# Kernel optimization log

Hardware: AMD Instinct MI355X
Metric: run time of the kernel (lower is better)

The kernel has to match this reference:

```python
"""One trunk layer (DEPTH layers in general) of a hybrid diffusion / flow-matching backbone, run for two request groups that share the same weights.

Per layer (post-norm DeepNorm, adaLN modulation, parallel gated branches):
  (shift, scale, gate) = SiLU(cond) @ w_ada + b_ada          cond = c (latent tokens) or c_ctx (context tokens)
  h = LN(x) * (1 + scale) + shift
  single combined projection h @ w_in -> [MLA q latent | MLA kv latent | decoupled rotary key |
                                         MLA gate path | S5 input | S5 gate path | merge gate A | merge gate B]
  branch A: multi-head latent attention (low-rank q / kv, decoupled rotary key, 2-D axial rotary on latent tokens)
            times SiLU(gate path A)
  branch B: bidirectional S5 (MIMO complex-diagonal SSM, ZOH, associative scan, one scan per direction) + D skip,
            GELU + GLU, times SiLU(gate path B)
  merged = sigmoid(gA) * (A @ w_pa) + sigmoid(gB) * (B @ w_pb);   y = gate * (merged @ w_o)
  x <- LN(ALPHA * x + y) * ln_g + ln_b
Context tokens read only context tokens; latent tokens read all context keys + all latent keys in one softmax,
and each latent S5 scan starts from its direction's final context state.

Inputs:
  x_prompt (BATCH, SEQ, D_MODEL), x_sample (DEC_BATCH, DEC_SEQ, D_MODEL)
  cache_ckv (DEC_BATCH, DEPTH, PAST_LEN, KV_LORA)        normalised compressed kv latent of context tokens
  cache_kpe (DEC_BATCH, DEPTH, PAST_LEN, ROPE_DIM)       decoupled key of context tokens (no position)
  state_s5_re / state_s5_im (DEC_BATCH, DEPTH, N_DIR, S5_GROUPS, S5_STATE)  final context scan states
  c (DEC_BATCH, D_MODEL), c_ctx (D_MODEL,), then weights.
Output tuple (y_prompt, y_sample, new_cache_ckv, new_cache_kpe, new_state_s5_re, new_state_s5_im):
  y_prompt (BATCH, SEQ, D_MODEL), y_sample (DEC_BATCH, DEC_SEQ, D_MODEL),
  new_cache_ckv (BATCH, DEPTH, SEQ, KV_LORA), new_cache_kpe (BATCH, DEPTH, SEQ, ROPE_DIM),
  new_state_s5_re / new_state_s5_im (BATCH, DEPTH, N_DIR, S5_GROUPS, S5_STATE).
"""
import math
import jax, jax.numpy as jnp
from jax import lax
import numpy as np

D_MODEL = 4096
BATCH = 16
SEQ = 256
DEPTH = 1
DEC_BATCH = 2
DEC_SEQ = 1024
PAST_LEN = 512

GRID_W = 64
N_HEADS = 16
NOPE_DIM = 128
ROPE_DIM = 64
V_DIM = 128
QK_DIM = NOPE_DIM + ROPE_DIM
Q_LORA = D_MODEL // 4
KV_LORA = D_MODEL // 8
MLA_W = N_HEADS * V_DIM
ROPE_BASE = 10000.0
AXIS_PAIRS = ROPE_DIM // 4
Q_BLOCK = 128
S5_W = D_MODEL // 2
S5_GROUP_CH = 16
S5_GROUPS = S5_W // S5_GROUP_CH
S5_STATE = 64
N_DIR = 2
ALPHA = (2.0 * DEPTH) ** 0.25
BETA = (8.0 * DEPTH) ** -0.25
LN_EPS = 1e-6
IN_SEGMENTS = (Q_LORA, KV_LORA, ROPE_DIM, MLA_W, S5_W, S5_W, D_MODEL, D_MODEL)
IN_COLS = sum(IN_SEGMENTS)


def _split_points():
    return [int(v) for v in np.cumsum(IN_SEGMENTS)[:-1]]


def _layernorm(x):
    xf = x.astype(jnp.float32)
    mu = jnp.mean(xf, axis=-1, keepdims=True)
    var = jnp.mean(jnp.square(xf - mu), axis=-1, keepdims=True)
    return ((xf - mu) * lax.rsqrt(var + LN_EPS)).astype(x.dtype)


def _rmsnorm(x, g):
    xf = x.astype(jnp.float32)
    y = xf * lax.rsqrt(jnp.mean(jnp.square(xf), axis=-1, keepdims=True) + LN_EPS)
    return y.astype(x.dtype) * g


def _axial_tables(n_tokens):
    rows = n_tokens // GRID_W
    t = jnp.arange(rows * GRID_W)
    row = (t // GRID_W).astype(jnp.float32)
    col = (t % GRID_W).astype(jnp.float32)
    inv = jnp.power(ROPE_BASE, -jnp.arange(AXIS_PAIRS, dtype=jnp.float32) / AXIS_PAIRS)
    ang_r = row[:, None] * inv[None, :]
    ang_c = col[:, None] * inv[None, :]
    return (jnp.cos(ang_r), jnp.sin(ang_r), jnp.cos(ang_c), jnp.sin(ang_c))


def _rot_half(x, cos, sin):
    x1, x2 = jnp.split(x, 2, axis=-1)
    return jnp.concatenate([x1 * cos - x2 * sin, x2 * cos + x1 * sin], axis=-1)


def _axial_rope(x, tabs):
    cr, sr, cc, sc = [t.astype(x.dtype) for t in tabs]
    xr, xc = jnp.split(x, 2, axis=-1)
    return jnp.concatenate([_rot_half(xr, cr, sr), _rot_half(xc, cc, sc)], axis=-1)


def _mla_attend(q_nope, q_pe, k_nope, k_pe, v):
    B, Lq = q_nope.shape[0], q_nope.shape[1]
    nb = Lq // Q_BLOCK
    scale = QK_DIM ** -0.5

    def block(args):
        qn, qp = args
        s = jnp.einsum("bqhd,bkhd->bhqk", qn, k_nope) + jnp.einsum("bqhr,bkr->bhqk", qp, k_pe)
        p = jax.nn.softmax(s.astype(jnp.float32) * scale, axis=-1).astype(v.dtype)
        return jnp.einsum("bhqk,bkhd->bqhd", p, v)

    qn_b = q_nope.reshape(B, nb, Q_BLOCK, N_HEADS, NOPE_DIM).swapaxes(0, 1)
    qp_b = q_pe.reshape(B, nb, Q_BLOCK, N_HEADS, ROPE_DIM).swapaxes(0, 1)
    out = lax.map(block, (qn_b, qp_b))
    return out.swapaxes(0, 1).reshape(B, Lq, N_HEADS * V_DIM)


def _s5_discretize(a_re, a_im, log_dt, b_re, b_im):
    a_re = a_re.astype(jnp.float32)
    a_im = a_im.astype(jnp.float32)
    dt = jnp.exp(log_dt.astype(jnp.float32))[:, None]
    mag = jnp.exp(dt * a_re)
    ab_re = mag * jnp.cos(dt * a_im)
    ab_im = mag * jnp.sin(dt * a_im)
    den = jnp.square(a_re) + jnp.square(a_im)
    p_re = ab_re - 1.0
    q_re = (p_re * a_re + ab_im * a_im) / den
    q_im = (ab_im * a_re - p_re * a_im) / den
    b_re = b_re.astype(jnp.float32)
    b_im = b_im.astype(jnp.float32)
    bb_re = q_re[..., None] * b_re - q_im[..., None] * b_im
    bb_im = q_re[..., None] * b_im + q_im[..., None] * b_re
    return ab_re, ab_im, bb_re, bb_im


def _affine_combine(e1, e2):
    a1r, a1i, b1r, b1i = e1
    a2r, a2i, b2r, b2i = e2
    return (a2r * a1r - a2i * a1i, a2r * a1i + a2i * a1r,
            a2r * b1r - a2i * b1i + b2r, a2r * b1i + a2i * b1r + b2i)


def _s5_scan(u, h0, ab_re, ab_im, bb_re, bb_im, c_re, c_im, reverse):
    bu_re = jnp.einsum("blgc,gnc->blgn", u, bb_re)
    bu_im = jnp.einsum("blgc,gnc->blgn", u, bb_im)
    a_re = jnp.broadcast_to(ab_re, bu_re.shape)
    a_im = jnp.broadcast_to(ab_im, bu_im.shape)
    pa_re, pa_im, x_re, x_im = lax.associative_scan(
        _affine_combine, (a_re, a_im, bu_re, bu_im), reverse=reverse, axis=1)
    if h0 is None:
        idx = 0 if reverse else -1
        final = (x_re[:, idx], x_im[:, idx])
    else:
        h_re = h0[0][:, None]
        h_im = h0[1][:, None]
        x_re, x_im = (x_re + pa_re * h_re - pa_im * h_im,
                      x_im + pa_re * h_im + pa_im * h_re)
        final = None
    y = (jnp.einsum("blgn,gcn->blgc", x_re, c_re)
         - jnp.einsum("blgn,gcn->blgc", x_im, c_im))
    return y, final


def _s5_branch(u, h0, a_re, a_im, log_dt, b_re, b_im, c_re, c_im, d_skip, w_glu, b_glu):
    B, L, W = u.shape
    uf = u.astype(jnp.float32)
    ug = uf.reshape(B, L, S5_GROUPS, S5_GROUP_CH)
    y = d_skip.astype(jnp.float32) * uf
    fin_re, fin_im = [], []
    for d in range(N_DIR):
        ab_re, ab_im, bb_re, bb_im = _s5_discretize(a_re[d], a_im[d], log_dt[d], b_re[d], b_im[d])
        h0_d = None if h0 is None else (h0[0][:, d].astype(jnp.float32), h0[1][:, d].astype(jnp.float32))
        y_d, fin = _s5_scan(ug, h0_d, ab_re, ab_im, bb_re, bb_im,
                            c_re[d].astype(jnp.float32), c_im[d].astype(jnp.float32), reverse=(d == 1))
        y = y + y_d.reshape(B, L, W)
        if fin is not None:
            fin_re.append(fin[0])
            fin_im.append(fin[1])
    y = jax.nn.gelu(y).astype(u.dtype)
    y = y * jax.nn.sigmoid(y @ w_glu + b_glu)
    if h0 is None:
        return y, (jnp.stack(fin_re, axis=1).astype(u.dtype), jnp.stack(fin_im, axis=1).astype(u.dtype))
    return y, None


def _layer(x, cond, ctx, w_ada, b_ada, w_in, g_qn, w_uq, g_kvn, w_ukv,
           s5_a_re, s5_a_im, s5_log_dt, s5_b_re, s5_b_im, s5_c_re, s5_c_im, s5_d,
           w_glu, b_glu, w_pa, w_pb, w_o, ln_g, ln_b):
    B, L, _ = x.shape
    mod = (jax.nn.silu(cond) @ w_ada + b_ada).reshape(-1, 1, 3 * D_MODEL)
    shift, scale, gate = jnp.split(mod, 3, axis=-1)
    h = _layernorm(x) * (1.0 + scale) + shift
    proj = h @ w_in
    cq, ckv_raw, kpe, za, ub, zb, ga, gb = jnp.split(proj, _split_points(), axis=-1)
    ckv = _rmsnorm(ckv_raw, g_kvn)
    q = (_rmsnorm(cq, g_qn) @ w_uq).reshape(B, L, N_HEADS, QK_DIM)
    q_nope, q_pe = q[..., :NOPE_DIM], q[..., NOPE_DIM:]
    kv = (ckv @ w_ukv).reshape(B, L, N_HEADS, NOPE_DIM + V_DIM)
    k_nope, v = kv[..., :NOPE_DIM], kv[..., NOPE_DIM:]
    s5_params = (s5_a_re, s5_a_im, s5_log_dt, s5_b_re, s5_b_im, s5_c_re, s5_c_im, s5_d, w_glu, b_glu)
    if ctx is None:
        attn = _mla_attend(q_nope, q_pe, k_nope, kpe, v)
        s5_y, s5_fin = _s5_branch(ub, None, *s5_params)
        new_state = (ckv, kpe, s5_fin[0], s5_fin[1])
    else:
        c_ckv, c_kpe, s_re, s_im = ctx
        tabs = _axial_tables(L)
        q_pe = _axial_rope(q_pe, [t[:, None, :] for t in tabs])
        k_pe = _axial_rope(kpe, tabs)
        P = c_ckv.shape[1]
        ckv_up = (c_ckv @ w_ukv).reshape(B, P, N_HEADS, NOPE_DIM + V_DIM)
        k_all = jnp.concatenate([k_nope, ckv_up[..., :NOPE_DIM]], axis=1)
        v_all = jnp.concatenate([v, ckv_up[..., NOPE_DIM:]], axis=1)
        kpe_all = jnp.concatenate([k_pe, c_kpe], axis=1)
        attn = _mla_attend(q_nope, q_pe, k_all, kpe_all, v_all)
        s5_y, _ = _s5_branch(ub, (s_re, s_im), *s5_params)
        new_state = None
    branch_a = attn * jax.nn.silu(za)
    branch_b = s5_y * jax.nn.silu(zb)
    merged = jax.nn.sigmoid(ga) * (branch_a @ w_pa) + jax.nn.sigmoid(gb) * (branch_b @ w_pb)
    y = gate * (merged @ w_o)
    x = _layernorm(ALPHA * x + y) * ln_g + ln_b
    return x, new_state


def setup_inputs(seed: int = 0) -> dict:
    key = jax.random.key(seed)
    ks = jax.random.split(key, 32)
    f32 = jnp.float32

    def nrm(k, shape, s):
        return jax.random.normal(k, shape, f32) * s

    n_idx = jnp.arange(S5_STATE, dtype=f32)
    return {
        "x_prompt": nrm(ks[0], (BATCH, SEQ, D_MODEL), 1.0),
        "x_sample": nrm(ks[1], (DEC_BATCH, DEC_SEQ, D_MODEL), 1.0),
        "cache_ckv": nrm(ks[2], (DEC_BATCH, DEPTH, PAST_LEN, KV_LORA), 1.0),
        "cache_kpe": nrm(ks[3], (DEC_BATCH, DEPTH, PAST_LEN, ROPE_DIM), 1.0),
        "state_s5_re": nrm(ks[4], (DEC_BATCH, DEPTH, N_DIR, S5_GROUPS, S5_STATE), 0.3),
        "state_s5_im": nrm(ks[5], (DEC_BATCH, DEPTH, N_DIR, S5_GROUPS, S5_STATE), 0.3),
        "c": nrm(ks[6], (DEC_BATCH, D_MODEL), 1.0),
        "c_ctx": nrm(ks[7], (D_MODEL,), 1.0),
        "w_ada": nrm(ks[8], (DEPTH, D_MODEL, 3 * D_MODEL), 0.5 * D_MODEL ** -0.5),
        "b_ada": nrm(ks[9], (DEPTH, 3 * D_MODEL), 0.02),
        "w_in": nrm(ks[10], (DEPTH, D_MODEL, IN_COLS), D_MODEL ** -0.5),
        "g_qn": 1.0 + nrm(ks[11], (DEPTH, Q_LORA), 0.02),
        "w_uq": nrm(ks[12], (DEPTH, Q_LORA, N_HEADS * QK_DIM), Q_LORA ** -0.5),
        "g_kvn": 1.0 + nrm(ks[13], (DEPTH, KV_LORA), 0.02),
        "w_ukv": nrm(ks[14], (DEPTH, KV_LORA, N_HEADS * (NOPE_DIM + V_DIM)), KV_LORA ** -0.5),
        "s5_a_re": -0.5 + nrm(ks[15], (DEPTH, N_DIR, S5_GROUPS, S5_STATE), 0.01),
        "s5_a_im": math.pi * n_idx + nrm(ks[16], (DEPTH, N_DIR, S5_GROUPS, S5_STATE), 0.01),
        "s5_log_dt": jax.random.uniform(ks[17], (DEPTH, N_DIR, S5_GROUPS), f32,
                                        math.log(1e-3), math.log(1e-1)),
        "s5_b_re": nrm(ks[18], (DEPTH, N_DIR, S5_GROUPS, S5_STATE, S5_GROUP_CH), (2.0 * S5_GROUP_CH) ** -0.5),
        "s5_b_im": nrm(ks[19], (DEPTH, N_DIR, S5_GROUPS, S5_STATE, S5_GROUP_CH), (2.0 * S5_GROUP_CH) ** -0.5),
        "s5_c_re": nrm(ks[20], (DEPTH, N_DIR, S5_GROUPS, S5_GROUP_CH, S5_STATE), (2.0 * S5_STATE) ** -0.5),
        "s5_c_im": nrm(ks[21], (DEPTH, N_DIR, S5_GROUPS, S5_GROUP_CH, S5_STATE), (2.0 * S5_STATE) ** -0.5),
        "s5_d": nrm(ks[22], (DEPTH, S5_W), 1.0),
        "w_glu": nrm(ks[23], (DEPTH, S5_W, S5_W), S5_W ** -0.5),
        "b_glu": nrm(ks[24], (DEPTH, S5_W), 0.02),
        "w_pa": nrm(ks[25], (DEPTH, MLA_W, D_MODEL), BETA * MLA_W ** -0.5),
        "w_pb": nrm(ks[26], (DEPTH, S5_W, D_MODEL), BETA * S5_W ** -0.5),
        "w_o": nrm(ks[27], (DEPTH, D_MODEL, D_MODEL), BETA * D_MODEL ** -0.5),
        "ln_g": 1.0 + nrm(ks[28], (DEPTH, D_MODEL), 0.02),
        "ln_b": nrm(ks[29], (DEPTH, D_MODEL), 0.02),
    }


def reference(x_prompt, x_sample, cache_ckv, cache_kpe, state_s5_re, state_s5_im, c, c_ctx,
              w_ada, b_ada, w_in, g_qn, w_uq, g_kvn, w_ukv,
              s5_a_re, s5_a_im, s5_log_dt, s5_b_re, s5_b_im, s5_c_re, s5_c_im, s5_d,
              w_glu, b_glu, w_pa, w_pb, w_o, ln_g, ln_b):
    weights = (w_ada, b_ada, w_in, g_qn, w_uq, g_kvn, w_ukv,
               s5_a_re, s5_a_im, s5_log_dt, s5_b_re, s5_b_im, s5_c_re, s5_c_im, s5_d,
               w_glu, b_glu, w_pa, w_pb, w_o, ln_g, ln_b)
    yp = x_prompt
    ys = x_sample
    ckv_l, kpe_l, sre_l, sim_l = [], [], [], []
    for l in range(DEPTH):
        lw = [w[l] for w in weights]
        yp, st = _layer(yp, c_ctx, None, *lw)
        ckv_l.append(st[0])
        kpe_l.append(st[1])
        sre_l.append(st[2])
        sim_l.append(st[3])
        ctx = (cache_ckv[:, l], cache_kpe[:, l], state_s5_re[:, l], state_s5_im[:, l])
        ys, _ = _layer(ys, c, ctx, *lw)
    new_cache_ckv = jnp.stack(ckv_l, axis=1)
    new_cache_kpe = jnp.stack(kpe_l, axis=1)
    new_state_s5_re = jnp.stack(sre_l, axis=1)
    new_state_s5_im = jnp.stack(sim_l, axis=1)
    return (yp, ys, new_cache_ckv, new_cache_kpe, new_state_s5_re, new_state_s5_im)
```

## Files before the change

kernel.hip:

```cpp
#include <hip/hip_runtime.h>
#include <hip/hip_cooperative_groups.h>
#include <cstdio>
#include <cstdint>
namespace cg = cooperative_groups;
namespace pg8 {
#define PG8_LAS __attribute__((address_space(3)))
typedef unsigned short bf16_t;
typedef short bf16x8 __attribute__((ext_vector_type(8)));
typedef float f32x4 __attribute__((ext_vector_type(4)));
typedef unsigned u32x4 __attribute__((ext_vector_type(4)));
constexpr int BM = 256, BK = 64, HALF = 128, HTB = HALF * BK * 2  , STAGE_BYTES = 8 * HTB, NXCD = 8, WGM = 8;

__host__ __device__ __forceinline__ int lds_byte(int r, int c) { const int st = (r >> 4) * 2 + (c >> 5), rr = r & 15, cc = c & 31, ob = rr * 64 + cc * 2; return st * 1024 + (ob ^ (((ob >> 9) & 1) << 5)); }
__host__ __device__ __forceinline__ void stage_rc(int b, int& R, int& C) { const int st = b / 1024, sb = b % 1024, swz = sb ^ (((sb >> 9) & 1) << 5); R = (st >> 1) * 16 + swz / 64; C = (st & 1) * 32 + (swz % 64) / 2; }
__host__ __device__ __forceinline__ int perm32(int rho) { const int n = rho >> 4, i = rho & 15; return 8 * (i >> 2) + 4 * n + (i & 3); }

struct Unit { int pm, pn; };
struct Gemm { const bf16_t* A; const bf16_t* Bt; int M, N, K; };

struct StaticOrder {
    int nM, nN, nwg, G, c;
    __host__ __device__ void init(int M, int N, int G_, int c_) { nM = M / BM; nN = N / BM; nwg = nM * nN; G = G_; c = c_; }
    __host__ __device__ bool next(int i, Unit& u) const {
        const long L = (long)i * G + c; if (L >= nwg) return false;
        int wgid = (int)L; { const int q = nwg / NXCD, r = nwg % NXCD, xcd = wgid % NXCD, off = wgid / NXCD; wgid = (xcd < r ? xcd * (q + 1) : r * (q + 1) + (xcd - r) * q) + off; }
        const int nig = WGM * nN, gid = wgid / nig, fm = gid * WGM, gsz = (nM - fm) < WGM ? (nM - fm) : WGM;
        u.pm = fm + ((wgid % nig) % gsz); u.pn = (wgid % nig) / gsz; return true;
    }
    __device__ __forceinline__ void a_ready(const Unit&) const {}
    __device__ __forceinline__ void done(const Unit&) const {}
};

__device__ __forceinline__ unsigned cvt_pk_bf16(float lo, float hi) { unsigned r; asm volatile("v_cvt_pk_bf16_f32 %0, %1, %2" : "=v"(r) : "v"(lo), "v"(hi)); return r; }
typedef float f32x2 __attribute__((ext_vector_type(2)));
typedef int i32x8 __attribute__((ext_vector_type(8)));
typedef int i32x4v __attribute__((ext_vector_type(4)));
__device__ __forceinline__ i32x8 cat8(bf16x8 lo, bf16x8 hi) { const i32x4v a = __builtin_bit_cast(i32x4v, lo), b = __builtin_bit_cast(i32x4v, hi); return __builtin_shufflevector(a, b, 0, 1, 2, 3, 4, 5, 6, 7); }
template <class Epi, class Sched, bool ALIGN_EPI = false, bool SP2 = false, bool FP8 = false>
__device__ __forceinline__ void gemm_phase(PG8_LAS unsigned char* lds, const Gemm g, const Sched& S, const Epi& E) {
    int tid_ = threadIdx.x; asm volatile("" : "+v"(tid_));
    const int tid = tid_, wid = __builtin_amdgcn_readfirstlane(tid >> 6), lane = tid & 63, wr = wid >> 2, wc = wid & 3, fr = lane & 15, fq = lane >> 4;
    const int K = g.K, nt = K / BK;
    unsigned voffA[2], voffB[2];
#pragma unroll
    for (int i = 0; i < 2; ++i) { int R, C; stage_rc(tid * 16 + i * 8192, R, C); const int Rb = Epi::PERM ? ((R & ~31) + perm32(R & 31)) : R;
        voffA[i] = (unsigned)(R * K + C) * 2u; voffB[i] = (unsigned)(Rb * K + C) * 2u; }
    const size_t kstep = (size_t)(BK * 2);
    const size_t hstep = (size_t)HALF * K * 2;
    const size_t tstep = 2 * hstep;
    const unsigned ldsw = (unsigned)wid * 1024u;
    const int aoff = lds_byte(wr * 64 + fr, fq * 8), boff = lds_byte(wc * 32 + fr, fq * 8);
#define PG8_SA(b, h) (((b) * 2 + (h)) * HTB)
#define PG8_SB(b, h) ((4 + (b) * 2 + (h)) * HTB)
#define PG8_STAGE(bufoff, gbase, voff) do { _Pragma("unroll") for (int _i = 0; _i < 2; ++_i) \
        __builtin_amdgcn_global_load_lds((const unsigned*)((const char*)(gbase) + (voff)[_i]), (PG8_LAS unsigned*)(lds + (bufoff) + ldsw + _i * 8192), 16, 0, 0); } while (0)
#define PG8_LDA(dst, b, h) do { if constexpr (FP8) { _Pragma("unroll") for (int m = 0; m < 4; ++m) dst##8[m] = cat8(*(const PG8_LAS bf16x8*)(lds + PG8_SA(b, h) + aoff + m * 2048), *(const PG8_LAS bf16x8*)(lds + PG8_SA(b, h) + aoff + m * 2048 + 1024)); } \
        else { _Pragma("unroll") for (int m = 0; m < 4; ++m) _Pragma("unroll") for (int k = 0; k < 2; ++k) dst[m][k] = *(const PG8_LAS bf16x8*)(lds + PG8_SA(b, h) + aoff + m * 2048 + k * 1024); } } while (0)
#define PG8_LDB(dst, b, h) do { if constexpr (FP8) { _Pragma("unroll") for (int n = 0; n < 2; ++n) dst##8[n] = cat8(*(const PG8_LAS bf16x8*)(lds + PG8_SB(b, h) + boff + n * 2048), *(const PG8_LAS bf16x8*)(lds + PG8_SB(b, h) + boff + n * 2048 + 1024)); } \
        else { _Pragma("unroll") for (int n = 0; n < 2; ++n) _Pragma("unroll") for (int k = 0; k < 2; ++k) dst[n][k] = *(const PG8_LAS bf16x8*)(lds + PG8_SB(b, h) + boff + n * 2048 + k * 1024); } } while (0)
#define PG8_MMA(ai, bj, At, Bt) do { __builtin_amdgcn_s_setprio(1); \
        if constexpr (FP8) { _Pragma("unroll") for (int m = 0; m < 4; ++m) _Pragma("unroll") for (int n = 0; n < 2; ++n) \
            asm volatile("v_mfma_f32_16x16x128_f8f6f4 %0, %1, %2, %0" : "+v"(acc[ai][bj][m][n]) : "v"(Bt##8[n]), "v"(At##8[m])); } \
        else { _Pragma("unroll") for (int m = 0; m < 4; ++m) _Pragma("unroll") for (int n = 0; n < 2; ++n) _Pragma("unroll") for (int k = 0; k < 2; ++k) \
            acc[ai][bj][m][n] = __builtin_amdgcn_mfma_f32_16x16x32_bf16(Bt[n][k], At[m][k], acc[ai][bj][m][n], 0, 0, 0); } \
        __builtin_amdgcn_s_setprio(0); } while (0)
#define PG8_WAIT_V(n) asm volatile("s_waitcnt vmcnt(" #n ")" ::: "memory")
#define PG8_WAIT_L(n) asm volatile("s_waitcnt lgkmcnt(" #n ")" ::: "memory")
#define PG8_BAR __builtin_amdgcn_s_barrier()
#define PG8_SCHED __builtin_amdgcn_sched_barrier(0)
    Unit cur, nxt; int ui = 0;
    if (!S.next(0, cur)) return;
    f32x4 acc[2][2][4][2];
#pragma unroll
    for (int a = 0; a < 2; ++a)
#pragma unroll
        for (int b = 0; b < 2; ++b)
#pragma unroll
            for (int m = 0; m < 4; ++m)
#pragma unroll
                for (int n = 0; n < 2; ++n) acc[a][b][m][n] = (f32x4){0.f, 0.f, 0.f, 0.f};
    bf16x8 At[4][2], B0[2][2], B1[2][2];
    i32x8 At8[4], B08[2], B18[2];
    const char* cA = (const char*)g.A + (size_t)cur.pm * tstep; const char* cB = (const char*)g.Bt + (size_t)cur.pn * tstep;
    S.a_ready(cur);
    if constexpr (SP2) {
        PG8_STAGE(PG8_SB(0, 0), cB, voffB); PG8_STAGE(PG8_SB(0, 1), cB + hstep, voffB); PG8_STAGE(PG8_SA(0, 0), cA, voffA); PG8_STAGE(PG8_SA(0, 1), cA + hstep, voffA);
        if (wr == 1) PG8_BAR;
        PG8_WAIT_V(2); PG8_BAR;
        PG8_STAGE(PG8_SB(1, 0), cB + kstep, voffB); PG8_STAGE(PG8_SA(1, 0), cA + kstep, voffA); PG8_STAGE(PG8_SB(1, 1), cB + hstep + kstep, voffB);
        PG8_WAIT_V(6); PG8_BAR;
    } else {
        PG8_STAGE(PG8_SB(0, 0), cB, voffB); PG8_STAGE(PG8_SA(0, 0), cA, voffA); PG8_STAGE(PG8_SB(0, 1), cB + hstep, voffB); PG8_STAGE(PG8_SA(0, 1), cA + hstep, voffA);
        if (wr == 1) PG8_BAR;
        PG8_WAIT_V(4); PG8_BAR;
        PG8_STAGE(PG8_SB(1, 0), cB + kstep, voffB); PG8_STAGE(PG8_SA(1, 0), cA + kstep, voffA); PG8_STAGE(PG8_SB(1, 1), cB + hstep + kstep, voffB);
        PG8_WAIT_V(6); PG8_BAR;
    }
    for (;;) {
        const bool has_next = S.next(ui + 1, nxt);
        const char* nA = has_next ? (const char*)g.A + (size_t)nxt.pm * tstep : cA; const char* nB = has_next ? (const char*)g.Bt + (size_t)nxt.pn * tstep : cB;
        for (int t = 0; t < nt; t += 2) {
            const bool last = (t == nt - 2);
            if constexpr (Epi::HAS_MID) { if (t == (nt >> 1)) { if constexpr (FP8) asm volatile("s_nop 7\n\ts_nop 7\n\ts_nop 7" ::: "memory"); E.mid(acc, cur, wr, wc, fr, fq); } }
            const char* a1 = cA + (size_t)(t + 1) * kstep;
            const char* a2 = last ? nA : cA + (size_t)(t + 2) * kstep; const char* b2 = last ? nB : cB + (size_t)(t + 2) * kstep;
            const char* a3 = a2 + kstep; const char* b3 = b2 + kstep;
            if (last && has_next) S.a_ready(nxt);
            if constexpr (SP2) {
            PG8_LDB(B0, 0, 0); PG8_LDB(B1, 0, 1); PG8_SCHED; PG8_LDA(At, 0, 0); PG8_STAGE(PG8_SA(1, 1), a1 + hstep, voffA);
            PG8_WAIT_V(8); PG8_WAIT_L(0); PG8_BAR; PG8_MMA(0, 0, At, B0); PG8_MMA(0, 1, At, B1); PG8_BAR; PG8_SCHED;
            PG8_LDA(At, 0, 1); PG8_STAGE(PG8_SB(0, 0), b2, voffB); PG8_STAGE(PG8_SB(0, 1), b2 + hstep, voffB); PG8_STAGE(PG8_SA(0, 0), a2, voffA);
            PG8_WAIT_V(8); PG8_WAIT_L(0); PG8_BAR; PG8_MMA(1, 0, At, B0); PG8_MMA(1, 1, At, B1); PG8_BAR; PG8_SCHED;
            PG8_LDB(B0, 1, 0); PG8_LDB(B1, 1, 1); PG8_SCHED; PG8_LDA(At, 1, 0); PG8_STAGE(PG8_SA(0, 1), a2 + hstep, voffA);
            PG8_WAIT_V(8); PG8_WAIT_L(0); PG8_BAR; PG8_MMA(0, 0, At, B0); PG8_MMA(0, 1, At, B1); PG8_BAR; PG8_SCHED;
            PG8_LDA(At, 1, 1); PG8_STAGE(PG8_SB(1, 0), b3, voffB); PG8_STAGE(PG8_SB(1, 1), b3 + hstep, voffB); PG8_STAGE(PG8_SA(1, 0), a3, voffA);
            PG8_WAIT_V(8); PG8_WAIT_L(0); PG8_BAR; PG8_MMA(1, 0, At, B0); PG8_MMA(1, 1, At, B1); PG8_BAR; PG8_SCHED;
            } else {
            PG8_LDB(B0, 0, 0); PG8_SCHED; PG8_LDA(At, 0, 0); PG8_STAGE(PG8_SA(1, 1), a1 + hstep, voffA);
            PG8_WAIT_L(8); PG8_BAR; PG8_WAIT_L(0); PG8_MMA(0, 0, At, B0); PG8_BAR; PG8_SCHED;
            PG8_LDB(B1, 0, 1); PG8_STAGE(PG8_SB(0, 0), b2, voffB);
            PG8_BAR; PG8_WAIT_L(0); PG8_MMA(0, 1, At, B1); PG8_BAR;
            PG8_LDA(At, 0, 1); PG8_STAGE(PG8_SA(0, 0), a2, voffA);
            PG8_BAR; PG8_WAIT_L(0); PG8_MMA(1, 0, At, B0); PG8_BAR; PG8_SCHED;
            PG8_STAGE(PG8_SB(0, 1), b2 + hstep, voffB);
            PG8_WAIT_V(6); PG8_BAR; PG8_MMA(1, 1, At, B1); PG8_BAR;
            PG8_LDB(B0, 1, 0); PG8_SCHED; PG8_LDA(At, 1, 0); PG8_STAGE(PG8_SA(0, 1), a2 + hstep, voffA);
            PG8_WAIT_L(8); PG8_BAR; PG8_WAIT_L(0); PG8_MMA(0, 0, At, B0); PG8_BAR; PG8_SCHED;
            PG8_LDB(B1, 1, 1); PG8_STAGE(PG8_SB(1, 0), b3, voffB);
            PG8_BAR; PG8_WAIT_L(0); PG8_MMA(0, 1, At, B1); PG8_BAR;
            PG8_LDA(At, 1, 1); PG8_STAGE(PG8_SA(1, 0), a3, voffA);
            PG8_BAR; PG8_WAIT_L(0); PG8_MMA(1, 0, At, B0); PG8_BAR; PG8_SCHED;
            PG8_STAGE(PG8_SB(1, 1), b3 + hstep, voffB);
            PG8_WAIT_V(6); PG8_BAR; PG8_MMA(1, 1, At, B1); PG8_BAR;
            }
        }
        if constexpr (ALIGN_EPI) { if (wr == 0) PG8_BAR; }
        if constexpr (FP8) asm volatile("s_nop 7\n\ts_nop 7\n\ts_nop 7" ::: "memory");
        if constexpr (!Epi::AFTER_DRAIN) { E(acc, cur, wr, wc, fr, fq); S.done(cur); }
        if (!has_next) break;
#pragma unroll
        for (int a = 0; a < 2; ++a)
#pragma unroll
            for (int b = 0; b < 2; ++b)
#pragma unroll
                for (int m = 0; m < 4; ++m)
#pragma unroll
                    for (int n = 0; n < 2; ++n) acc[a][b][m][n] = (f32x4){0.f, 0.f, 0.f, 0.f};
        cur = nxt; cA = nA; cB = nB; ++ui;
        if constexpr (ALIGN_EPI) { if (wr == 1) PG8_BAR; }
    }
    PG8_WAIT_V(0);
    if constexpr (!ALIGN_EPI) { if (wr == 0) PG8_BAR; }
    PG8_BAR;
    if constexpr (Epi::AFTER_DRAIN) { E.fused(acc, cur, wr, wc, fr, fq, lds, wid, lane); S.done(cur); }
#undef PG8_SA
#undef PG8_SB
#undef PG8_STAGE
#undef PG8_LDA
#undef PG8_LDB
#undef PG8_MMA
#undef PG8_WAIT_V
#undef PG8_WAIT_L
#undef PG8_BAR
#undef PG8_SCHED
}
}

#define LAS __attribute__((address_space(3)))
typedef unsigned short bf16;
typedef float f32x4 __attribute__((ext_vector_type(4)));
typedef unsigned u32x4 __attribute__((ext_vector_type(4)));
typedef unsigned u32x2 __attribute__((ext_vector_type(2)));
typedef short bf16x8 __attribute__((ext_vector_type(8)));
using pg8::cvt_pk_bf16;

constexpr int NWAVES = 8, NTHR = 512;
constexpr int DM = 4096, NP = 4096, NS = 2048, MT = 6144, NKV = 7168;
constexpr int QL = 1024, KVL = 512, RD = 64, MLAW = 2048, S5W = 2048;
constexpr int INC = 15936, INP = 16128;
constexpr float LN_EPS = 1e-6f;
constexpr float ALPHA = 1.189207115002721f;

constexpr size_t MiB = 1u << 20;
constexpr size_t WS_CTL = 0, CTL_ZERO_BYTES = 64 * 1024;
constexpr size_t WS_MODP = 1 * MiB;
constexpr size_t WS_MOD = WS_MODP + 768 * 1024;
constexpr size_t WS_WIN8 = 2 * MiB;
constexpr size_t WS_WINB = 66 * MiB;
constexpr size_t WS_WUQ8 = 88 * MiB;
constexpr size_t WS_WK8 = 91 * MiB;
constexpr size_t WS_WV8 = 92 * MiB;
constexpr size_t WS_WGLU8 = 93 * MiB;
constexpr size_t WS_WPAB8 = 97 * MiB;
constexpr size_t WS_WO8 = 113 * MiB;
constexpr size_t WS_H8 = 130 * MiB;
constexpr size_t WS_H = 154 * MiB;
constexpr size_t WS_CQ = 186 * MiB;
constexpr size_t WS_CKVR = 210 * MiB;
constexpr size_t WS_KPE = 222 * MiB;
constexpr size_t WS_UB = 224 * MiB;
constexpr size_t WS_SZA = 272 * MiB;
constexpr size_t WS_SZB = 296 * MiB;
constexpr size_t WS_SGA = 320 * MiB;
constexpr size_t WS_SGB = 368 * MiB;
constexpr size_t WS_CQN8 = 416 * MiB;
constexpr size_t WS_CKV8 = 422 * MiB;
constexpr size_t WS_KPEB = 426 * MiB;
constexpr size_t WS_Q = 428 * MiB;
constexpr size_t WS_KN = 464 * MiB;
constexpr size_t WS_VT = 492 * MiB;
constexpr size_t WS_YS5 = 520 * MiB;
constexpr size_t WS_Y5 = 616 * MiB;
constexpr size_t WS_Y58 = 640 * MiB;
constexpr size_t WS_AB8 = 652 * MiB;
constexpr size_t WS_MG8 = 676 * MiB;
constexpr size_t WS_END = 700 * MiB;
constexpr float S_WIN = 64.f, S_WUQ = 32.f, S_WKV = 16.f, S_WGLU = 32.f, S_WP = 64.f, S_WO = 64.f, S_Y5 = 4.f, S_AB = 4.f, S_MG = 16.f;

constexpr size_t O_Y = 0, O_CKV = (size_t)MT * DM, O_KPE = O_CKV + (size_t)NP * KVL, O_SRE = O_KPE + (size_t)NP * RD, O_SIM = O_SRE + 16 * 2 * 128 * 64;

constexpr int LDS_BYTES = 147456;
#ifndef PHASE_MASK
#define PHASE_MASK 0x1ff
#endif

#define LDS_WAIT() asm volatile("s_waitcnt lgkmcnt(0)" ::: "memory")
#define VM_WAIT() asm volatile("s_waitcnt vmcnt(0)" ::: "memory")

__device__ __forceinline__ unsigned f2bf(float f) { unsigned u = __builtin_bit_cast(unsigned, f); return (u + 0x7fffu + ((u >> 16) & 1u)) >> 16; }
__device__ __forceinline__ float bf2f(unsigned b) { return __builtin_bit_cast(float, b << 16); }
__device__ __forceinline__ float bflo(unsigned w) { return __builtin_bit_cast(float, w << 16); }
__device__ __forceinline__ float bfhi(unsigned w) { return __builtin_bit_cast(float, w & 0xffff0000u); }
__device__ __forceinline__ float clamp8(float x) { return __builtin_amdgcn_fmed3f(x, -448.0f, 448.0f); }
__device__ __forceinline__ unsigned pk_fp8x4(float a, float b, float c, float d) {
    int r = __builtin_amdgcn_cvt_pk_fp8_f32(clamp8(a), clamp8(b), 0, false); r = __builtin_amdgcn_cvt_pk_fp8_f32(clamp8(c), clamp8(d), r, true); return (unsigned)r; }
__device__ __forceinline__ float fast_rcp(float x) { return __builtin_amdgcn_rcpf(x); }
__device__ __forceinline__ float sigmoidf_(float x) { return fast_rcp(1.0f + __expf(-x)); }
__device__ __forceinline__ float siluf_(float x) { return x * sigmoidf_(x); }
__device__ __forceinline__ float gelu_tanh(float x) {
    const float z = 0.7978845608028654f * (x + 0.044715f * x * x * x);
    const float t = 1.0f - 2.0f * fast_rcp(__expf(2.0f * z) + 1.0f);
    return 0.5f * x * (1.0f + t);
}
__device__ __forceinline__ float wave_sum(float v) {
#pragma unroll
    for (int o = 1; o < 64; o <<= 1) v += __shfl_xor(v, o);
    return v;
}
__device__ __forceinline__ void sincos_acc(float x, float& s, float& c) {
    const float k = rintf(x * 0.15915494309189535f);
    float r = fmaf(-k, 6.2831854820251465f, x);
    r = fmaf(-k, -1.7484555e-7f, r);
    float sgn = 1.0f;
    if (r > 1.5707963267948966f) { r = 3.14159274101257324f - r; r += -8.742278e-8f; sgn = -1.0f; }
    else if (r < -1.5707963267948966f) { r = -3.14159274101257324f - r; r -= -8.742278e-8f; sgn = -1.0f; }
    const float r2 = r * r;
    float ps = 1.0f / 6227020800.0f;
    ps = fmaf(ps, r2, -1.0f / 39916800.0f); ps = fmaf(ps, r2, 1.0f / 362880.0f); ps = fmaf(ps, r2, -1.0f / 5040.0f);
    ps = fmaf(ps, r2, 1.0f / 120.0f); ps = fmaf(ps, r2, -1.0f / 6.0f);
    s = fmaf(ps * r2, r, r);
    float pc = -1.0f / 87178291200.0f;
    pc = fmaf(pc, r2, 1.0f / 479001600.0f); pc = fmaf(pc, r2, -1.0f / 3628800.0f); pc = fmaf(pc, r2, 1.0f / 40320.0f);
    pc = fmaf(pc, r2, -1.0f / 720.0f); pc = fmaf(pc, r2, 1.0f / 24.0f); pc = fmaf(pc, r2, -0.5f);
    c = sgn * fmaf(pc, r2, 1.0f);
}
__device__ __forceinline__ float rope_inv(int i) { return exp2f(-(float)i * (13.287712379549449f / 16.0f)); }

__device__ __forceinline__ void p0_tile(const float* __restrict__ W, int ldw, int k0, int n0, unsigned char* W8, bf16* WB, float sc, int ldk, int drow0, int koff, LAS float* scr, int lane) {
    const int n4 = lane & 15, kq = lane >> 4;
    f32x4 v[16];
#pragma unroll
    for (int i = 0; i < 16; ++i) v[i] = *(const f32x4*)(W + (size_t)(k0 + 4 * i + kq) * ldw + n0 + 4 * n4);
#pragma unroll
    for (int i = 0; i < 16; ++i) { const int kk = 4 * i + kq;
        scr[(4 * n4 + 0) * 65 + kk] = v[i].x; scr[(4 * n4 + 1) * 65 + kk] = v[i].y; scr[(4 * n4 + 2) * 65 + kk] = v[i].z; scr[(4 * n4 + 3) * 65 + kk] = v[i].w; }
    LDS_WAIT();
    const int c = lane & 7;
#pragma unroll
    for (int j = 0; j < 8; ++j) { const int n = (lane >> 3) + 8 * j; const LAS float* s = scr + n * 65 + 8 * c;
        const float a0 = s[0], a1 = s[1], a2 = s[2], a3 = s[3], a4 = s[4], a5 = s[5], a6 = s[6], a7 = s[7];
        u32x2 q; q.x = pk_fp8x4(a0 * sc, a1 * sc, a2 * sc, a3 * sc); q.y = pk_fp8x4(a4 * sc, a5 * sc, a6 * sc, a7 * sc);
        *(u32x2*)(W8 + (size_t)(drow0 + n) * ldk + koff + k0 + 8 * c) = q;
        if (WB) { u32x4 o; o.x = cvt_pk_bf16(a0, a1); o.y = cvt_pk_bf16(a2, a3); o.z = cvt_pk_bf16(a4, a5); o.w = cvt_pk_bf16(a6, a7);
            *(u32x4*)(WB + (size_t)(drow0 + n) * ldk + koff + k0 + 8 * c) = o; } }
    LDS_WAIT();
}

struct EpiIn {
    static constexpr bool PERM = true, AFTER_DRAIN = false, HAS_MID = false;
    float* cq; float* ckvr; float* kpe; float* ub; bf16* sza; bf16* szb; bf16* sga; bf16* sgb; int pm_off, pn_off; float sc;
    __device__ __forceinline__ void operator()(const f32x4 (&acc)[2][2][4][2], const pg8::Unit& u, int wr, int wc, int fr, int fq) const {
        const int pn = u.pn + pn_off;
        int mode, ld, cb, ncol = 256; float* fp = nullptr; bf16* bp = nullptr;
        if (pn < 2) { mode = 0; fp = ckvr; ld = KVL; cb = pn * 256; }
        else if (pn < 3) { mode = 0; fp = kpe; ld = RD; cb = 0; ncol = 64; }
        else if (pn < 11) { mode = 0; fp = ub; ld = S5W; cb = (pn - 3) * 256; }
        else if (pn < 15) { mode = 0; fp = cq; ld = QL; cb = (pn - 11) * 256; }
        else if (pn < 23) { mode = 1; bp = sza; ld = MLAW; cb = (pn - 15) * 256; }
        else if (pn < 31) { mode = 1; bp = szb; ld = S5W; cb = (pn - 23) * 256; }
        else if (pn < 47) { mode = 2; bp = sga; ld = DM; cb = (pn - 31) * 256; }
        else { mode = 2; bp = sgb; ld = DM; cb = (pn - 47) * 256; }
        int zero_; asm volatile("v_mov_b32 %0, 0" : "=v"(zero_));
        const int row0 = (u.pm + pm_off) * 256 + wr * 64 + fr + zero_, c0 = wc * 32 + 8 * fq;
#pragma unroll
        for (int ai = 0; ai < 2; ++ai)
#pragma unroll
            for (int m = 0; m < 4; ++m) { const size_t row = (size_t)(row0 + ai * 128 + m * 16);
#pragma unroll
                for (int bj = 0; bj < 2; ++bj) { const int c = bj * 128 + c0; const f32x4 v0 = acc[ai][bj][m][0] * sc, v1 = acc[ai][bj][m][1] * sc;
                    if (mode == 0) { if (c < ncol) { float* p = fp + row * ld + cb + c; *(f32x4*)p = v0; *(f32x4*)(p + 4) = v1; } }
                    else { float a[8] = {v0[0], v0[1], v0[2], v0[3], v1[0], v1[1], v1[2], v1[3]};
#pragma unroll
                        for (int e = 0; e < 8; ++e) { const float sg = sigmoidf_(a[e]); a[e] = (mode == 1) ? a[e] * sg : sg; }
                        u32x4 w; w.x = cvt_pk_bf16(a[0], a[1]); w.y = cvt_pk_bf16(a[2], a[3]); w.z = cvt_pk_bf16(a[4], a[5]); w.w = cvt_pk_bf16(a[6], a[7]);
                        *(u32x4*)(bp + row * ld + cb + c) = w; } } }
    }
};
struct EpiStore {
    static constexpr bool PERM = true, AFTER_DRAIN = false, HAS_MID = false;
    bf16* O; int ldc; float sc;
    __device__ __forceinline__ void operator()(const f32x4 (&acc)[2][2][4][2], const pg8::Unit& u, int wr, int wc, int fr, int fq) const {
        int zero_; asm volatile("v_mov_b32 %0, 0" : "=v"(zero_));
        const int row0 = u.pm * 256 + wr * 64 + fr + zero_, c0 = u.pn * 256 + wc * 32 + 8 * fq;
#pragma unroll
        for (int ai = 0; ai < 2; ++ai)
#pragma unroll
            for (int m = 0; m < 4; ++m) { bf16* rp = O + (size_t)(row0 + ai * 128 + m * 16) * ldc + c0;
#pragma unroll
                for (int bj = 0; bj < 2; ++bj) { const f32x4 v0 = acc[ai][bj][m][0] * sc, v1 = acc[ai][bj][m][1] * sc;
                    u32x4 w; w.x = cvt_pk_bf16(v0[0], v0[1]); w.y = cvt_pk_bf16(v0[2], v0[3]); w.z = cvt_pk_bf16(v1[0], v1[1]); w.w = cvt_pk_bf16(v1[2], v1[3]);
                    *(u32x4*)(rp + bj * 128) = w; } }
    }
};
struct EpiGlu {
    static constexpr bool PERM = true, AFTER_DRAIN = false, HAS_MID = false;
    const bf16* y5; const bf16* szb; const float* bglu; unsigned char* ab8; float sc;
    __device__ __forceinline__ void operator()(const f32x4 (&acc)[2][2][4][2], const pg8::Unit& u, int wr, int wc, int fr, int fq) const {
        int zero_; asm volatile("v_mov_b32 %0, 0" : "=v"(zero_));
        const int row0 = u.pm * 256 + wr * 64 + fr + zero_, c0 = u.pn * 256 + wc * 32 + 8 * fq;
#pragma unroll
        for (int bj = 0; bj < 2; ++bj) { const int c = c0 + bj * 128; const f32x4 b0 = *(const f32x4*)(bglu + c), b1 = *(const f32x4*)(bglu + c + 4);
#pragma unroll
            for (int ai = 0; ai < 2; ++ai)
#pragma unroll
                for (int m = 0; m < 4; ++m) { const size_t row = (size_t)(row0 + ai * 128 + m * 16);
                    const u32x4 yv = *(const u32x4*)(y5 + row * S5W + c), zv = *(const u32x4*)(szb + row * S5W + c);
                    const f32x4 v0 = acc[ai][bj][m][0] * sc + b0, v1 = acc[ai][bj][m][1] * sc + b1;
                    float r[8];
                    r[0] = bflo(yv.x) * sigmoidf_(v0[0]) * bflo(zv.x); r[1] = bfhi(yv.x) * sigmoidf_(v0[1]) * bfhi(zv.x);
                    r[2] = bflo(yv.y) * sigmoidf_(v0[2]) * bflo(zv.y); r[3] = bfhi(yv.y) * sigmoidf_(v0[3]) * bfhi(zv.y);
                    r[4] = bflo(yv.z) * sigmoidf_(v1[0]) * bflo(zv.z); r[5] = bfhi(yv.z) * sigmoidf_(v1[1]) * bfhi(zv.z);
                    r[6] = bflo(yv.w) * sigmoidf_(v1[2]) * bflo(zv.w); r[7] = bfhi(yv.w) * sigmoidf_(v1[3]) * bfhi(zv.w);
                    u32x2 w; w.x = pk_fp8x4(r[0] * S_AB, r[1] * S_AB, r[2] * S_AB, r[3] * S_AB); w.y = pk_fp8x4(r[4] * S_AB, r[5] * S_AB, r[6] * S_AB, r[7] * S_AB);
                    *(u32x2*)(ab8 + row * DM + MLAW + c) = w; } }
    }
};
struct EpiMerge {
    static constexpr bool PERM = true, AFTER_DRAIN = false, HAS_MID = true;
    const bf16* sga; const bf16* sgb; unsigned char* mg8; float sc;
    __device__ __forceinline__ void mid(f32x4 (&acc)[2][2][4][2], const pg8::Unit& u, int wr, int wc, int fr, int fq) const {
        int zero_; asm volatile("v_mov_b32 %0, 0" : "=v"(zero_));
        const int row0 = u.pm * 256 + wr * 64 + fr + zero_, c0 = u.pn * 256 + wc * 32 + 8 * fq;
#pragma unroll
        for (int ai = 0; ai < 2; ++ai)
#pragma unroll
            for (int m = 0; m < 4; ++m) { const size_t row = (size_t)(row0 + ai * 128 + m * 16);
#pragma unroll
                for (int bj = 0; bj < 2; ++bj) { const int c = c0 + bj * 128;
                    const u32x4 av = *(const u32x4*)(sga + row * DM + c), bv = *(const u32x4*)(sgb + row * DM + c);
                    f32x4 r0, r1;
                    r0[0] = bflo(av.x) * fast_rcp(bflo(bv.x)); r0[1] = bfhi(av.x) * fast_rcp(bfhi(bv.x)); r0[2] = bflo(av.y) * fast_rcp(bflo(bv.y)); r0[3] = bfhi(av.y) * fast_rcp(bfhi(bv.y));
                    r1[0] = bflo(av.z) * fast_rcp(bflo(bv.z)); r1[1] = bfhi(av.z) * fast_rcp(bfhi(bv.z)); r1[2] = bflo(av.w) * fast_rcp(bflo(bv.w)); r1[3] = bfhi(av.w) * fast_rcp(bfhi(bv.w));
                    acc[ai][bj][m][0] = acc[ai][bj][m][0] * r0; acc[ai][bj][m][1] = acc[ai][bj][m][1] * r1; }
                asm volatile("" ::: "memory"); }
    }
    __device__ __forceinline__ void operator()(const f32x4 (&acc)[2][2][4][2], const pg8::Unit& u, int wr, int wc, int fr, int fq) const {
        int zero_; asm volatile("v_mov_b32 %0, 0" : "=v"(zero_));
        const int row0 = u.pm * 256 + wr * 64 + fr + zero_, c0 = u.pn * 256 + wc * 32 + 8 * fq;
#pragma unroll
        for (int ai = 0; ai < 2; ++ai)
#pragma unroll
            for (int m = 0; m < 4; ++m) { const size_t row = (size_t)(row0 + ai * 128 + m * 16);
#pragma unroll
                for (int bj = 0; bj < 2; ++bj) { const int c = c0 + bj * 128; const f32x4 v0 = acc[ai][bj][m][0] * sc, v1 = acc[ai][bj][m][1] * sc;
                    const u32x4 bv = *(const u32x4*)(sgb + row * DM + c);
                    u32x2 w; w.x = pk_fp8x4(v0[0] * bflo(bv.x), v0[1] * bfhi(bv.x), v0[2] * bflo(bv.y), v0[3] * bfhi(bv.y));
                    w.y = pk_fp8x4(v1[0] * bflo(bv.z), v1[1] * bfhi(bv.z), v1[2] * bflo(bv.w), v1[3] * bfhi(bv.w));
                    *(u32x2*)(mg8 + row * DM + c) = w; } }
    }
};
struct EpiOut {
    static constexpr bool PERM = true, AFTER_DRAIN = false, HAS_MID = false;
    const float* xp; const float* xs; const float* gate; float* out; float sc;
    __device__ __forceinline__ void operator()(const f32x4 (&acc)[2][2][4][2], const pg8::Unit& u, int wr, int wc, int fr, int fq) const {
        const int rt = u.pm * 256; const int cond = rt < NP ? 0 : (rt < NP + 1024 ? 1 : 2);
        const float* xb = rt < NP ? xp : xs - (size_t)NP * DM;
        int zero_; asm volatile("v_mov_b32 %0, 0" : "=v"(zero_));
        const int row0 = rt + wr * 64 + fr + zero_, c0 = u.pn * 256 + wc * 32 + 8 * fq;
#pragma unroll
        for (int bj = 0; bj < 2; ++bj) { const int c = c0 + bj * 128; const f32x4 g0 = *(const f32x4*)(gate + cond * DM + c) * sc, g1 = *(const f32x4*)(gate + cond * DM + c + 4) * sc;
#pragma unroll
            for (int ai = 0; ai < 2; ++ai)
#pragma unroll
                for (int m = 0; m < 4; ++m) { const size_t off = (size_t)(row0 + ai * 128 + m * 16) * DM + c;
                    const f32x4 x0 = *(const f32x4*)(xb + off), x1 = *(const f32x4*)(xb + off + 4);
                    *(f32x4*)(out + off) = x0 * ALPHA + g0 * acc[ai][bj][m][0]; *(f32x4*)(out + off + 4) = x1 * ALPHA + g1 * acc[ai][bj][m][1]; } }
    }
};

constexpr int S5_WLDS = 10240 + 4352 + 1024;
__device__ __forceinline__ void s5_task(const float* ub, float* ys, int row0, int L, int g, int d,
                                        const float* __restrict__ a_re, const float* __restrict__ a_im, const float* __restrict__ log_dt,
                                        const float* __restrict__ b_re, const float* __restrict__ b_im, const float* __restrict__ c_re, const float* __restrict__ c_im,
                                        const float* h0re, const float* h0im, float* fre, float* fim, LAS unsigned char* wl, int lane) {
    LAS float* BuS = (LAS float*)wl; LAS unsigned char* Xs = wl + 10240; LAS float* par = (LAS float*)(wl + 10240 + 4352);
    const int fr = lane & 15, fq = lane >> 4;
    const int pg = d * 128 + g;
    float abr, abi;
    {
        const float ar = a_re[pg * 64 + lane], ai = a_im[pg * 64 + lane], dt = __expf(log_dt[pg]);
        const float mag = __expf(dt * ar); float sn, cs; sincos_acc(dt * ai, sn, cs);
        abr = mag * cs; abi = mag * sn;
        const float den = ar * ar + ai * ai, pr = abr - 1.0f;
        const float qr = (pr * ar + abi * ai) / den, qi = (abi * ar - pr * ai) / den;
        par[lane] = qr; par[64 + lane] = qi;
    }
    LDS_WAIT();
    bf16x8 Bre[4], Bim[4];
#pragma unroll
    for (int nb = 0; nb < 4; ++nb) { const int n = 16 * nb + fr; const float qr = par[n], qi = par[64 + n];
        const float* br = b_re + ((size_t)pg * 64 + n) * 16 + 8 * (fq & 1); const float* bi = b_im + ((size_t)pg * 64 + n) * 16 + 8 * (fq & 1);
        const f32x4 r0 = *(const f32x4*)br, r1 = *(const f32x4*)(br + 4), i0 = *(const f32x4*)bi, i1 = *(const f32x4*)(bi + 4);
        const f32x4 e0 = r0 * qr - i0 * qi, e1 = r1 * qr - i1 * qi, f0 = i0 * qr + r0 * qi, f1 = i1 * qr + r1 * qi;
        u32x4 wr_, wi_; wr_.x = cvt_pk_bf16(e0[0], e0[1]); wr_.y = cvt_pk_bf16(e0[2], e0[3]); wr_.z = cvt_pk_bf16(e1[0], e1[1]); wr_.w = cvt_pk_bf16(e1[2], e1[3]);
        wi_.x = cvt_pk_bf16(f0[0], f0[1]); wi_.y = cvt_pk_bf16(f0[2], f0[3]); wi_.z = cvt_pk_bf16(f1[0], f1[1]); wi_.w = cvt_pk_bf16(f1[2], f1[3]);
        Bre[nb] = __builtin_bit_cast(bf16x8, wr_); Bim[nb] = __builtin_bit_cast(bf16x8, wi_); }
    bf16x8 Cf[4];
#pragma unroll
    for (int ks = 0; ks < 4; ++ks) { const float* cp = ((ks < 2) ? c_re : c_im) + ((size_t)pg * 16 + fr) * 64 + 32 * (ks & 1) + 8 * fq; const float sg = (ks < 2) ? 1.0f : -1.0f;
        const f32x4 v0 = *(const f32x4*)cp * sg, v1 = *(const f32x4*)(cp + 4) * sg;
        u32x4 w; w.x = cvt_pk_bf16(v0[0], v0[1]); w.y = cvt_pk_bf16(v0[2], v0[3]); w.z = cvt_pk_bf16(v1[0], v1[1]); w.w = cvt_pk_bf16(v1[2], v1[3]);
        Cf[ks] = __builtin_bit_cast(bf16x8, w); }
    float xr = 0.f, xi = 0.f;
    if (h0re) { xr = h0re[lane]; xi = h0im[lane]; }
    const int nch = L >> 4;
    const float* ucol = ub + (size_t)g * 16 + 8 * (fq & 1);
    f32x4 un0, un1;
    { const int t0 = d ? (L - 16) : 0; const float* up = ucol + (size_t)(row0 + t0 + fr) * S5W; un0 = *(const f32x4*)up; un1 = *(const f32x4*)(up + 4); }
    for (int ch = 0; ch < nch; ++ch) {
        const int t0 = d ? (L - 16 - 16 * ch) : 16 * ch;
        const f32x4 u0 = un0, u1 = un1;
        if (ch + 1 < nch) { const int t1 = d ? (t0 - 16) : (t0 + 16); const float* up = ucol + (size_t)(row0 + t1 + fr) * S5W; un0 = *(const f32x4*)up; un1 = *(const f32x4*)(up + 4); }
        float uu[8] = {u0[0], u0[1], u0[2], u0[3], u1[0], u1[1], u1[2], u1[3]};
        if (fq >= 2) {
#pragma unroll
            for (int e = 0; e < 8; ++e) uu[e] = uu[e] - bf2f(f2bf(uu[e]));
        }
        u32x4 aw; aw.x = cvt_pk_bf16(uu[0], uu[1]); aw.y = cvt_pk_bf16(uu[2], uu[3]); aw.z = cvt_pk_bf16(uu[4], uu[5]); aw.w = cvt_pk_bf16(uu[6], uu[7]);
        const bf16x8 Af = __builtin_bit_cast(bf16x8, aw);
#pragma unroll
        for (int nb = 0; nb < 4; ++nb) {
            const f32x4 z = {0.f, 0.f, 0.f, 0.f};
            const f32x4 br = __builtin_amdgcn_mfma_f32_16x16x32_bf16(Af, Bre[nb], z, 0, 0, 0);
            const f32x4 bi = __builtin_amdgcn_mfma_f32_16x16x32_bf16(Af, Bim[nb], z, 0, 0, 0);
            *(LAS f32x4*)(BuS + (16 * nb + fr) * 20 + 4 * fq) = br;
            *(LAS f32x4*)(BuS + 1280 + (16 * nb + fr) * 20 + 4 * fq) = bi;
        }
        LDS_WAIT();
#pragma unroll
        for (int jj = 0; jj < 4; ++jj) { const int j = d ? (3 - jj) : jj;
            const f32x4 vr = *(const LAS f32x4*)(BuS + lane * 20 + 4 * j), vi = *(const LAS f32x4*)(BuS + 1280 + lane * 20 + 4 * j);
#pragma unroll
            for (int ii = 0; ii < 4; ++ii) { const int i = d ? (3 - ii) : ii;
                const float nr = fmaf(abr, xr, fmaf(-abi, xi, vr[i])), ni = fmaf(abr, xi, fmaf(abi, xr, vi[i]));
                xr = nr; xi = ni;
                const int t = 4 * j + i;
                *(LAS unsigned short*)(Xs + t * 272 + lane * 2) = (unsigned short)f2bf(xr);
                *(LAS unsigned short*)(Xs + t * 272 + 128 + lane * 2) = (unsigned short)f2bf(xi); } }
        LDS_WAIT();
        f32x4 y = {0.f, 0.f, 0.f, 0.f};
#pragma unroll
        for (int ks = 0; ks < 4; ++ks) { const bf16x8 xa = *(const LAS bf16x8*)(Xs + fr * 272 + (32 * ks + 8 * fq) * 2);
            y = __builtin_amdgcn_mfma_f32_16x16x32_bf16(xa, Cf[ks], y, 0, 0, 0); }
        float* yp = ys + (size_t)(row0 + t0 + 4 * fq) * S5W + g * 16 + fr;
        yp[0] = y[0]; yp[S5W] = y[1]; yp[2 * S5W] = y[2]; yp[3 * S5W] = y[3];
        LDS_WAIT();
    }
    if (fre) { fre[lane] = xr; fim[lane] = xi; }
}

constexpr int ATT_KB = 64 * 400, ATT_VB = 128 * 144, ATT_BUF = ATT_KB + ATT_VB;
__device__ __forceinline__ void attn_unit(const bf16* Q, const bf16* KN, const bf16* KPEB, const bf16* VT, const bf16* sza, unsigned char* ab8,
                                          int qrow0, int h, int nt, int nt1, int key1, int key2, int rope_t0  ,
                                          LAS unsigned char* lds, int tid, int wave, int lane) {
    const int fr = lane & 15, fq = lane >> 4;
    bf16x8 qf[2][6];
#pragma unroll
    for (int qb = 0; qb < 2; ++qb) { const bf16* qp = Q + (size_t)(qrow0 + 32 * wave + 16 * qb + fr) * 3072 + h * 192 + 8 * fq;
#pragma unroll
        for (int ks = 0; ks < 6; ++ks) qf[qb][ks] = __builtin_bit_cast(bf16x8, *(const u32x4*)(qp + 32 * ks)); }
    if (rope_t0 >= 0) {
#pragma unroll
        for (int qb = 0; qb < 2; ++qb) { const int tq = rope_t0 + 32 * wave + 16 * qb + fr;
#pragma unroll
            for (int half = 0; half < 2; ++half) { const float pos = (float)(half == 0 ? (tq >> 6) : (tq & 63));
                u32x4 w = __builtin_bit_cast(u32x4, qf[qb][4 + half]);
                float v[8] = {bflo(w.x), bfhi(w.x), bflo(w.y), bfhi(w.y), bflo(w.z), bfhi(w.z), bflo(w.w), bfhi(w.w)};
                float o[8];
#pragma unroll
                for (int j = 0; j < 8; ++j) { const float pv = __shfl_xor(v[j], 32);
                    float sn, cs; sincos_acc(pos * rope_inv(8 * (fq & 1) + j), sn, cs);
                    o[j] = (fq < 2) ? (v[j] * cs - pv * sn) : (v[j] * cs + pv * sn); }
                w.x = cvt_pk_bf16(o[0], o[1]); w.y = cvt_pk_bf16(o[2], o[3]); w.z = cvt_pk_bf16(o[4], o[5]); w.w = cvt_pk_bf16(o[6], o[7]);
                qf[qb][4 + half] = __builtin_bit_cast(bf16x8, w); } }
    }
    f32x4 oacc[2][8];
#pragma unroll
    for (int qb = 0; qb < 2; ++qb)
#pragma unroll
        for (int db = 0; db < 8; ++db) oacc[qb][db] = (f32x4){0.f, 0.f, 0.f, 0.f};
    float mrun[2] = {-1e30f, -1e30f}, lrun[2] = {0.f, 0.f};
    const float SC = 0.07216878364870322f * 1.4426950408889634f;
    u32x4 sk0, sk1, sp, sv0, sv1;
    const int kr = tid >> 4, kc = tid & 15;
    const int pr = tid >> 3, pc = tid & 7;
    const int vr = tid >> 3, vc = tid & 7;
#define ATT_LOAD(t) do { const int key0_ = ((t) < nt1) ? key1 + 64 * (t) : key2 + 64 * ((t) - nt1); \
        sk0 = *(const u32x4*)(KN + (size_t)(key0_ + kr) * 2048 + h * 128 + 8 * kc); sk1 = *(const u32x4*)(KN + (size_t)(key0_ + kr + 32) * 2048 + h * 128 + 8 * kc); \
        sp = *(const u32x4*)(KPEB + (size_t)(key0_ + pr) * 64 + 8 * pc); \
        sv0 = *(const u32x4*)(VT + (size_t)(h * 128 + vr) * NKV + key0_ + 8 * vc); sv1 = *(const u32x4*)(VT + (size_t)(h * 128 + vr + 64) * NKV + key0_ + 8 * vc); } while (0)
#define ATT_STORE(b) do { LAS unsigned char* kb_ = lds + (b) * ATT_BUF; LAS unsigned char* vb_ = kb_ + ATT_KB; \
        *(LAS u32x4*)(kb_ + kr * 400 + kc * 16) = sk0; *(LAS u32x4*)(kb_ + (kr + 32) * 400 + kc * 16) = sk1; *(LAS u32x4*)(kb_ + pr * 400 + 256 + pc * 16) = sp; \
        *(LAS u32x4*)(vb_ + vr * 144 + vc * 16) = sv0; *(LAS u32x4*)(vb_ + (vr + 64) * 144 + vc * 16) = sv1; } while (0)
    ATT_LOAD(0); ATT_STORE(0);
    __syncthreads();
    for (int t = 0; t < nt; ++t) {
        if (t + 1 < nt) ATT_LOAD(t + 1);
        const LAS unsigned char* kb = lds + (t & 1) * ATT_BUF; const LAS unsigned char* vb = kb + ATT_KB;
        f32x4 s[2][4];
#pragma unroll
        for (int qb = 0; qb < 2; ++qb)
#pragma unroll
            for (int kb4 = 0; kb4 < 4; ++kb4) s[qb][kb4] = (f32x4){0.f, 0.f, 0.f, 0.f};
#pragma unroll
        for (int ks = 0; ks < 6; ++ks)
#pragma unroll
            for (int kb4 = 0; kb4 < 4; ++kb4) { const bf16x8 kf = *(const LAS bf16x8*)(kb + (16 * kb4 + fr) * 400 + (32 * ks + 8 * fq) * 2);
                s[0][kb4] = __builtin_amdgcn_mfma_f32_16x16x32_bf16(kf, qf[0][ks], s[0][kb4], 0, 0, 0);
                s[1][kb4] = __builtin_amdgcn_mfma_f32_16x16x32_bf16(kf, qf[1][ks], s[1][kb4], 0, 0, 0); }
        bf16x8 pf[2][2];
#pragma unroll
        for (int qb = 0; qb < 2; ++qb) {
            float mx = -1e30f;
#pragma unroll
            for (int kb4 = 0; kb4 < 4; ++kb4) { s[qb][kb4] = s[qb][kb4] * SC; mx = fmaxf(mx, fmaxf(fmaxf(s[qb][kb4][0], s[qb][kb4][1]), fmaxf(s[qb][kb4][2], s[qb][kb4][3]))); }
            mx = fmaxf(mx, __shfl_xor(mx, 16)); mx = fmaxf(mx, __shfl_xor(mx, 32));
            const float mnew = fmaxf(mrun[qb], mx), alpha = exp2f(mrun[qb] - mnew); mrun[qb] = mnew;
            float ps = 0.f;
#pragma unroll
            for (int kb4 = 0; kb4 < 4; ++kb4) {
#pragma unroll
                for (int i = 0; i < 4; ++i) { const float p = exp2f(s[qb][kb4][i] - mnew); s[qb][kb4][i] = p; ps += p; } }
            lrun[qb] = lrun[qb] * alpha + ps;
#pragma unroll
            for (int db = 0; db < 8; ++db) oacc[qb][db] = oacc[qb][db] * alpha;
#pragma unroll
            for (int kk = 0; kk < 2; ++kk) { u32x4 w; w.x = cvt_pk_bf16(s[qb][2 * kk][0], s[qb][2 * kk][1]); w.y = cvt_pk_bf16(s[qb][2 * kk][2], s[qb][2 * kk][3]);
                w.z = cvt_pk_bf16(s[qb][2 * kk + 1][0], s[qb][2 * kk + 1][1]); w.w = cvt_pk_bf16(s[qb][2 * kk + 1][2], s[qb][2 * kk + 1][3]);
                pf[qb][kk] = __builtin_bit_cast(bf16x8, w); }
        }
#pragma unroll
        for (int db = 0; db < 8; ++db)
#pragma unroll
            for (int kk = 0; kk < 2; ++kk) { const LAS unsigned char* vp = vb + (16 * db + fr) * 144 + (32 * kk + 4 * fq) * 2;
                const u32x2 lo = *(const LAS u32x2*)vp, hi = *(const LAS u32x2*)(vp + 32);
                u32x4 w; w.x = lo.x; w.y = lo.y; w.z = hi.x; w.w = hi.y; const bf16x8 vf = __builtin_bit_cast(bf16x8, w);
                oacc[0][db] = __builtin_amdgcn_mfma_f32_16x16x32_bf16(vf, pf[0][kk], oacc[0][db], 0, 0, 0);
                oacc[1][db] = __builtin_amdgcn_mfma_f32_16x16x32_bf16(vf, pf[1][kk], oacc[1][db], 0, 0, 0); }
        if (t + 1 < nt) ATT_STORE((t + 1) & 1);
        __syncthreads();
    }
#undef ATT_LOAD
#undef ATT_STORE
#pragma unroll
    for (int qb = 0; qb < 2; ++qb) { float l = lrun[qb]; l += __shfl_xor(l, 16); l += __shfl_xor(l, 32); const float inv = 1.0f / l;
        const size_t row = (size_t)(qrow0 + 32 * wave + 16 * qb + fr);
#pragma unroll
        for (int db = 0; db < 8; ++db) { const int dcol = h * 128 + 16 * db + 4 * fq; const u32x2 zv = *(const u32x2*)(sza + row * MLAW + dcol); const f32x4 o = oacc[qb][db] * inv;
            *(unsigned*)(ab8 + row * DM + dcol) = pk_fp8x4(o[0] * bflo(zv.x) * S_AB, o[1] * bfhi(zv.x) * S_AB, o[2] * bflo(zv.y) * S_AB, o[3] * bfhi(zv.y) * S_AB); } }
}

#define XB_TMO      128
#define XB_XCNT(j)  (256  + 64 * (j))
#define XB_XSUB(j)  (1280 + 64 * (j))
#define XB_XGEN(j)  (2304 + 64 * (j))
#define XB_TOP      3328
#define XB_TOPGEN   3392
#define XCD_BAR_WORDS 3456
#define XB_SPIN_CAP (1u << 18)

__device__ __forceinline__ unsigned xb_ld(unsigned* p)              { return __hip_atomic_load(p, __ATOMIC_RELAXED, __HIP_MEMORY_SCOPE_AGENT); }
__device__ __forceinline__ unsigned xb_add(unsigned* p, unsigned v) { return __hip_atomic_fetch_add(p, v, __ATOMIC_RELAXED, __HIP_MEMORY_SCOPE_AGENT); }
__device__ __forceinline__ unsigned xb_xcc_id() { return (unsigned)__builtin_amdgcn_s_getreg((3 << 11) | 20) & 0xFu; }
#define XB_SPIN(cond, bar) do { unsigned _sp = 0; while (cond) { __builtin_amdgcn_s_sleep(1); \
    if ((++_sp & 255u) == 0u) { if (xb_ld(&(bar)[XB_TMO])) break; if (_sp > XB_SPIN_CAP) { atomicAdd(&(bar)[XB_TMO], 1u); break; } } } } while (0)

struct XcdBarrier {
    unsigned* bar; unsigned x;
    volatile LAS unsigned* st;
};

__device__ __forceinline__ XcdBarrier xcd_barrier_post(unsigned* bar, volatile LAS unsigned* st) {
    XcdBarrier b; b.bar = bar; b.x = xb_xcc_id(); b.st = st;
    if (threadIdx.x == 0) (void)xb_add(&bar[XB_XCNT(b.x)], 1u);
    return b;
}
__device__ __forceinline__ void xcd_barrier_complete(unsigned* bar, unsigned x, unsigned& nloc, unsigned& nx) {
    const unsigned G = gridDim.x * gridDim.y * gridDim.z;
    unsigned sum, cnt, mine, sp = 0u;
    for (;;) {
        sum = 0u; cnt = 0u; mine = 0u;
#pragma unroll
        for (unsigned j = 0; j < 16; ++j) { const unsigned c = xb_ld(&bar[XB_XCNT(j)]); sum += c; cnt += (c > 0u) ? 1u : 0u; mine = (j == x) ? c : mine; }
        if (sum == G) break;
        __builtin_amdgcn_s_sleep(1);
        if ((++sp & 255u) == 0u) { if (xb_ld(&bar[XB_TMO])) break; if (sp > XB_SPIN_CAP) { atomicAdd(&bar[XB_TMO], 1u); break; } }
    }
    nloc = mine > 0u ? mine : 1u; nx = cnt > 0u ? cnt : 1u;
}

__device__ __forceinline__ void xcd_barrier(const XcdBarrier& b) {
    asm volatile("s_waitcnt vmcnt(0)" ::: "memory");
    __syncthreads();
    if (threadIdx.x == 0) {
        unsigned* bar = b.bar;
        __builtin_amdgcn_s_waitcnt(0);
        unsigned nloc = b.st[0], nx = b.st[1];
        if (nloc == 0u) { xcd_barrier_complete(bar, b.x, nloc, nx); b.st[0] = nloc; b.st[1] = nx; }
        const unsigned old = xb_add(&bar[XB_XSUB(b.x)], 1u);
        const unsigned gen = old / nloc;
        if (old + 1u == (gen + 1u) * nloc) {
            __builtin_amdgcn_fence(__ATOMIC_RELEASE, "agent");
            asm volatile("s_waitcnt vmcnt(0)" ::: "memory");
            const unsigned og = xb_add(&bar[XB_TOP], 1u);
            const unsigned tg = og / nx;
            if (og + 1u == (tg + 1u) * nx) xb_add(&bar[XB_TOPGEN], 1u);
            else XB_SPIN(xb_ld(&bar[XB_TOPGEN]) == tg, bar);
            __builtin_amdgcn_fence(__ATOMIC_ACQUIRE, "agent");
            xb_add(&bar[XB_XGEN(b.x)], 1u);
            asm volatile("s_waitcnt vmcnt(0)" ::: "memory");
        } else {
            XB_SPIN(xb_ld(&bar[XB_XGEN(b.x)]) == gen, bar);
            __builtin_amdgcn_fence(__ATOMIC_ACQUIRE, "agent");
            asm volatile("s_waitcnt vmcnt(0)" ::: "memory");
        }
    }
    __syncthreads();
}

struct ListOrder {
    int n, pm0, pn0, pm1, pn1, pm2, pn2;
    __device__ __forceinline__ bool next(int i, pg8::Unit& u) const { if (i >= n) return false; u.pm = (i == 0) ? pm0 : ((i == 1) ? pm1 : pm2); u.pn = (i == 0) ? pn0 : ((i == 1) ? pn1 : pn2); return true; }
    __device__ __forceinline__ void a_ready(const pg8::Unit&) const {}
    __device__ __forceinline__ void done(const pg8::Unit&) const {}
};
struct Params { const float* in[30]; float* out; unsigned char* ws; };

#define x_prompt (P.in[0])
#define x_sample (P.in[1])
#define cache_ckv (P.in[2])
#define cache_kpe (P.in[3])
#define st_re (P.in[4])
#define st_im (P.in[5])
#define c_in (P.in[6])
#define c_ctx (P.in[7])
#define w_ada (P.in[8])
#define b_ada (P.in[9])
#define w_in (P.in[10])
#define g_qn (P.in[11])
#define w_uq (P.in[12])
#define g_kvn (P.in[13])
#define w_ukv (P.in[14])
#define s5_a_re (P.in[15])
#define s5_a_im (P.in[16])
#define s5_log_dt (P.in[17])
#define s5_b_re (P.in[18])
#define s5_b_im (P.in[19])
#define s5_c_re (P.in[20])
#define s5_c_im (P.in[21])
#define s5_d (P.in[22])
#define w_glu (P.in[23])
#define b_glu (P.in[24])
#define w_pa (P.in[25])
#define w_pb (P.in[26])
#define w_o (P.in[27])
#define ln_g (P.in[28])
#define ln_b (P.in[29])
#define out (P.out)
#define modp ((float*)(P.ws + WS_MODP))
#define gatev ((float*)(P.ws + WS_MOD))
#define WIN8 ((unsigned char*)(P.ws + WS_WIN8))
#define WINB ((bf16*)(P.ws + WS_WINB))
#define WUQ8 ((unsigned char*)(P.ws + WS_WUQ8))
#define WK8 ((unsigned char*)(P.ws + WS_WK8))
#define WV8 ((unsigned char*)(P.ws + WS_WV8))
#define WGLU8 ((unsigned char*)(P.ws + WS_WGLU8))
#define WPAB8 ((unsigned char*)(P.ws + WS_WPAB8))
#define WO8 ((unsigned char*)(P.ws + WS_WO8))
#define H8 ((unsigned char*)(P.ws + WS_H8))
#define H ((bf16*)(P.ws + WS_H))
#define CQ ((float*)(P.ws + WS_CQ))
#define CKVR ((float*)(P.ws + WS_CKVR))
#define KPE ((float*)(P.ws + WS_KPE))
#define UB ((float*)(P.ws + WS_UB))
#define SZA ((bf16*)(P.ws + WS_SZA))
#define SZB ((bf16*)(P.ws + WS_SZB))
#define SGA ((bf16*)(P.ws + WS_SGA))
#define SGB ((bf16*)(P.ws + WS_SGB))
#define CQN8 ((unsigned char*)(P.ws + WS_CQN8))
#define CKV8 ((unsigned char*)(P.ws + WS_CKV8))
#define KPEB ((bf16*)(P.ws + WS_KPEB))
#define Q ((bf16*)(P.ws + WS_Q))
#define KN ((bf16*)(P.ws + WS_KN))
#define VT ((bf16*)(P.ws + WS_VT))
#define YS5 ((float*)(P.ws + WS_YS5))
#define Y5 ((bf16*)(P.ws + WS_Y5))
#define Y58 ((unsigned char*)(P.ws + WS_Y58))
#define AB8 ((unsigned char*)(P.ws + WS_AB8))
#define MG8 ((unsigned char*)(P.ws + WS_MG8))
__global__ void __launch_bounds__(NTHR, 2) hybrid_fwd(Params P) {
    extern __shared__ __attribute__((aligned(16))) unsigned char lds_raw[];
    LAS unsigned char* lds = (LAS unsigned char*)lds_raw;
    cg::grid_group grid = cg::this_grid();
    const int tid = threadIdx.x, lane = tid & 63, wave = __builtin_amdgcn_readfirstlane(tid >> 6);
    const int wg = blockIdx.x, G = gridDim.x;
    const int gw = wg * NWAVES + wave, NGW = G * NWAVES;
    volatile LAS unsigned* bst = (volatile LAS unsigned*)(lds + LDS_BYTES - 64);
    if (tid < 16) bst[tid] = 0u;
    __syncthreads();
    const XcdBarrier xbar = xcd_barrier_post((unsigned*)(P.ws + WS_CTL) + 1024, bst);
#define GRID_BAR() xcd_barrier(xbar)

    if constexpr ((PHASE_MASK >> 0) & 1)
    {
        LAS float* scr = (LAS float*)(lds + wave * 16640);
        constexpr int I_IN = 64 * 249, I_UQ = 16 * 48, I_UKV = 8 * 64, I_GLU = 32 * 32, I_PA = 32 * 64, I_PB = 32 * 64, I_O = 64 * 64;
        constexpr int NITEMS = I_IN + I_UQ + I_UKV + I_GLU + I_PA + I_PB + I_O;
        for (int it = gw; it < NITEMS; it += NGW) {
            int r = it;
            if (r < I_IN) { const int kb = r / 249, nb = r % 249, n0 = 64 * nb;
                int dr;
                if (n0 < 1024) dr = 2816 + n0; else if (n0 < 1536) dr = n0 - 1024; else if (n0 < 1600) dr = 512 + (n0 - 1536); else if (n0 < 3648) dr = 3840 + (n0 - 1600);
                else if (n0 < 5696) dr = 768 + (n0 - 3648); else if (n0 < 7744) dr = 5888 + (n0 - 5696); else if (n0 < 11840) dr = 7936 + (n0 - 7744); else dr = 12032 + (n0 - 11840);
                p0_tile(w_in, INC, 64 * kb, n0, WIN8, (dr < 2816) ? WINB : nullptr, S_WIN, DM, dr, 0, scr, lane); continue; } r -= I_IN;
            if (r < I_UQ) { const int kb = r / 48, nb = r % 48; p0_tile(w_uq, 3072, 64 * kb, 64 * nb, WUQ8, nullptr, S_WUQ, QL, 64 * nb, 0, scr, lane); continue; } r -= I_UQ;
            if (r < I_UKV) { const int kb = r / 64, nb = r % 64, hh = nb >> 2, jj = nb & 3;
                p0_tile(w_ukv, 4096, 64 * kb, 64 * nb, (jj < 2) ? WK8 : WV8, nullptr, S_WKV, KVL, hh * 128 + (jj & 1) * 64, 0, scr, lane); continue; } r -= I_UKV;
            if (r < I_GLU) { const int kb = r / 32, nb = r % 32; p0_tile(w_glu, S5W, 64 * kb, 64 * nb, WGLU8, nullptr, S_WGLU, S5W, 64 * nb, 0, scr, lane); continue; } r -= I_GLU;
            if (r < I_PA) { const int kb = r / 64, nb = r % 64; p0_tile(w_pa, DM, 64 * kb, 64 * nb, WPAB8, nullptr, S_WP, DM, 64 * nb, 0, scr, lane); continue; } r -= I_PA;
            if (r < I_PB) { const int kb = r / 64, nb = r % 64; p0_tile(w_pb, DM, 64 * kb, 64 * nb, WPAB8, nullptr, S_WP, DM, 64 * nb, MLAW, scr, lane); continue; } r -= I_PB;
            { const int kb = r / 64, nb = r % 64; p0_tile(w_o, DM, 64 * kb, 64 * nb, WO8, nullptr, S_WO, DM, 64 * nb, 0, scr, lane); }
        }
        for (int i = wg * NTHR + tid; i < (1024 * KVL) / 4; i += G * NTHR) { const f32x4 v = *(const f32x4*)(cache_ckv + 4 * (size_t)i);
            *(unsigned*)(CKV8 + (size_t)MT * KVL + 4 * (size_t)i) = pk_fp8x4(v[0], v[1], v[2], v[3]); }
        for (int i = wg * NTHR + tid; i < (1024 * RD) / 4; i += G * NTHR) { const f32x4 v = *(const f32x4*)(cache_kpe + 4 * (size_t)i);
            u32x2 w; w.x = cvt_pk_bf16(v[0], v[1]); w.y = cvt_pk_bf16(v[2], v[3]); *(u32x2*)(KPEB + (size_t)MT * RD + 4 * (size_t)i) = w; }
        __syncthreads();
        if (wg < 240) {
            const int slab = wg % 48, kc = wg / 48, k0 = (kc * 4096) / 5, k1 = ((kc + 1) * 4096) / 5;
            f32x4 a0 = {0.f, 0.f, 0.f, 0.f}, a1 = a0, a2 = a0;
            const float* wp = w_ada + slab * 256 + 4 * lane;
#pragma unroll 4
            for (int k = k0 + wave; k < k1; k += NWAVES) {
                const f32x4 w = *(const f32x4*)(wp + (size_t)k * 12288);
                const float s0 = siluf_(c_ctx[k]), s1 = siluf_(c_in[k]), s2 = siluf_(c_in[DM + k]);
                a0 += w * s0; a1 += w * s1; a2 += w * s2;
            }
            LAS f32x4* red = (LAS f32x4*)lds;
            red[(wave * 3 + 0) * 64 + lane] = a0; red[(wave * 3 + 1) * 64 + lane] = a1; red[(wave * 3 + 2) * 64 + lane] = a2;
            __syncthreads();
            if (tid < 192) { const int cnd = tid >> 6, l = tid & 63; f32x4 s = red[cnd * 64 + l];
#pragma unroll
                for (int w = 1; w < 8; ++w) s += red[(w * 3 + cnd) * 64 + l];
                *(f32x4*)(modp + ((size_t)kc * 3 + cnd) * 12288 + slab * 256 + 4 * l) = s; }
        }
    }
    grid.sync();

    if constexpr ((PHASE_MASK >> 1) & 1)
    {
        { const int i = wg * NTHR + tid; if (i < 3 * DM) { const int cnd = i / DM, col = i % DM; float s = b_ada[2 * DM + col];
#pragma unroll
                for (int kc = 0; kc < 5; ++kc) s += modp[((size_t)kc * 3 + cnd) * 12288 + 2 * DM + col];
                gatev[i] = s; } }
        LAS float* sh = (LAS float*)lds; LAS float* sc1 = sh + DM;
        int cur_c = -1;
        for (int u = wg; u < 768; u += G) {
            const int cnd = u < 512 ? 0 : (u < 640 ? 1 : 2);
            if (cnd != cur_c) {
                __syncthreads();
                for (int col = tid; col < DM; col += NTHR) { float s = b_ada[col], t = b_ada[DM + col];
#pragma unroll
                    for (int kc = 0; kc < 5; ++kc) { s += modp[((size_t)kc * 3 + cnd) * 12288 + col]; t += modp[((size_t)kc * 3 + cnd) * 12288 + DM + col]; }
                    sh[col] = s; sc1[col] = 1.0f + t; }
                __syncthreads();
                cur_c = cnd;
            }
            const int row = 8 * u + wave;
            const float* xr = (row < NP) ? x_prompt + (size_t)row * DM : x_sample + (size_t)(row - NP) * DM;
            f32x4 v[16]; float s = 0.f;
#pragma unroll
            for (int j = 0; j < 16; ++j) { v[j] = *(const f32x4*)(xr + 4 * lane + 256 * j); s += (v[j][0] + v[j][1]) + (v[j][2] + v[j][3]); }
            const float mean = wave_sum(s) * (1.0f / DM); float s2 = 0.f;
#pragma unroll
            for (int j = 0; j < 16; ++j) { v[j] = v[j] - mean; s2 += (v[j][0] * v[j][0] + v[j][1] * v[j][1]) + (v[j][2] * v[j][2] + v[j][3] * v[j][3]); }
            const float rstd = 1.0f / sqrtf(wave_sum(s2) * (1.0f / DM) + LN_EPS);
            unsigned char* h8 = H8 + (size_t)row * DM; bf16* hr = H + (size_t)row * DM;
#pragma unroll
            for (int j = 0; j < 16; ++j) { const int col = 4 * lane + 256 * j; const f32x4 a = *(const LAS f32x4*)(sc1 + col), b = *(const LAS f32x4*)(sh + col);
                const f32x4 o = v[j] * rstd * a + b; *(unsigned*)(h8 + col) = pk_fp8x4(o[0], o[1], o[2], o[3]);
                if (row < NP) { u32x2 w; w.x = cvt_pk_bf16(o[0], o[1]); w.y = cvt_pk_bf16(o[2], o[3]); *(u32x2*)(hr + col) = w; } }
        }
    }
    GRID_BAR();

    if constexpr ((PHASE_MASK >> 2) & 1)
    {
        { pg8::Gemm g{(const bf16*)H8, (const bf16*)(WIN8 + (size_t)2816 * DM), MT, INP - 2816, DM / 2}; pg8::StaticOrder S; S.init(MT, INP - 2816, G, wg);
          EpiIn E{CQ, CKVR, KPE, UB, SZA, SZB, SGA, SGB, 0, 11, 1.0f / S_WIN};
          pg8::gemm_phase<EpiIn, pg8::StaticOrder, true, true, true>(lds, g, S, E); }
        __syncthreads();
        { pg8::Gemm g{(const bf16*)(H8 + (size_t)NP * DM), (const bf16*)WIN8, NS, 2816, DM / 2}; pg8::StaticOrder S; S.init(NS, 2816, G, (wg + 32) % G);
          EpiIn E{CQ, CKVR, KPE, UB, SZA, SZB, SGA, SGB, 16, 0, 1.0f / S_WIN};
          pg8::gemm_phase<EpiIn, pg8::StaticOrder, true, true, true>(lds, g, S, E); }
        __syncthreads();
        { pg8::Gemm g{H, WINB, NP, 2816, DM}; pg8::StaticOrder S; S.init(NP, 2816, G, (wg + 200) % G);
          EpiIn E{CQ, CKVR, KPE, UB, SZA, SZB, SGA, SGB, 0, 0, 1.0f};
          pg8::gemm_phase<EpiIn, pg8::StaticOrder, true, true, false>(lds, g, S, E); }
    }
    GRID_BAR();

    if constexpr ((PHASE_MASK >> 3) & 1)
    {
        for (int row = gw; row < MT; row += NGW) {
            {
                f32x4 v[4]; float s = 0.f;
#pragma unroll
                for (int j = 0; j < 4; ++j) { v[j] = *(const f32x4*)(CQ + (size_t)row * QL + 4 * lane + 256 * j); s += (v[j][0] * v[j][0] + v[j][1] * v[j][1]) + (v[j][2] * v[j][2] + v[j][3] * v[j][3]); }
                const float rs = 1.0f / sqrtf(wave_sum(s) * (1.0f / QL) + LN_EPS);
#pragma unroll
                for (int j = 0; j < 4; ++j) { const int col = 4 * lane + 256 * j; const f32x4 gq = *(const f32x4*)(g_qn + col); const f32x4 o = v[j] * rs * gq;
                    *(unsigned*)(CQN8 + (size_t)row * QL + col) = pk_fp8x4(o[0], o[1], o[2], o[3]); }
            }
            {
                f32x4 v[2]; float s = 0.f;
#pragma unroll
                for (int j = 0; j < 2; ++j) { v[j] = *(const f32x4*)(CKVR + (size_t)row * KVL + 4 * lane + 256 * j); s += (v[j][0] * v[j][0] + v[j][1] * v[j][1]) + (v[j][2] * v[j][2] + v[j][3] * v[j][3]); }
                const float rs = 1.0f / sqrtf(wave_sum(s) * (1.0f / KVL) + LN_EPS);
#pragma unroll
                for (int j = 0; j < 2; ++j) { const int col = 4 * lane + 256 * j; const f32x4 gk = *(const f32x4*)(g_kvn + col); const f32x4 o = v[j] * rs * gk;
                    *(unsigned*)(CKV8 + (size_t)row * KVL + col) = pk_fp8x4(o[0], o[1], o[2], o[3]);
                    if (row < NP) *(f32x4*)(out + O_CKV + (size_t)row * KVL + col) = o; }
            }
            {
                const float kv = KPE[(size_t)row * RD + lane]; float o = kv;
                if (row < NP) out[O_KPE + (size_t)row * RD + lane] = kv;
                else { const int t = (row - NP) & 1023; const float pos = (float)((lane < 32) ? (t >> 6) : (t & 63)); const float pv = __shfl_xor(kv, 16);
                    float sn, cs; sincos_acc(pos * rope_inv(lane & 15), sn, cs);
                    o = ((lane & 16) == 0) ? (kv * cs - pv * sn) : (kv * cs + pv * sn); }
                KPEB[(size_t)row * RD + lane] = (bf16)f2bf(o);
            }
        }
        LAS unsigned char* wl = lds + wave * S5_WLDS;
        if (wave < 2) {
            const int id = wg * 2 + wave;
            if (id < 512) { const int b = id >> 8, g = (id & 255) >> 1, d = id & 1;
                s5_task(UB, YS5 + (size_t)d * MT * S5W, NP + b * 1024, 1024, g, d, s5_a_re, s5_a_im, s5_log_dt, s5_b_re, s5_b_im, s5_c_re, s5_c_im,
                        st_re + ((size_t)(b * 2 + d) * 128 + g) * 64, st_im + ((size_t)(b * 2 + d) * 128 + g) * 64, nullptr, nullptr, wl, lane); }
        } else {
            for (int j = 0; j < 3; ++j) { const int pid = wg * 6 + (wave - 2) + 1536 * j;
                if (pid < 4096) { const int d = pid & 1, pgi = pid >> 1, b = pgi >> 7, g = pgi & 127;
                    s5_task(UB, YS5 + (size_t)d * MT * S5W, b * 256, 256, g, d, s5_a_re, s5_a_im, s5_log_dt, s5_b_re, s5_b_im, s5_c_re, s5_c_im,
                            nullptr, nullptr, out + O_SRE + ((size_t)(b * 2 + d) * 128 + g) * 64, out + O_SIM + ((size_t)(b * 2 + d) * 128 + g) * 64, wl, lane); } }
        }
        VM_WAIT();
        __syncthreads();
        for (int pi = 0; pi < 10; ++pi) {
            int row0, L, g;
            if (pi == 0) { if (wg >= 256) continue; row0 = NP + (wg >> 7) * 1024; L = 1024; g = wg & 127; }
            else { const int pp = (pi - 1) % 3, j = (pi - 1) / 3; const int pgi = wg * 3 + pp + 768 * j; if (pgi >= 2048) continue; row0 = (pgi >> 7) * 256; L = 256; g = pgi & 127; }
            for (int it = tid; it < L * 4; it += NTHR) { const int t = it >> 2, q4 = it & 3; const size_t off = (size_t)(row0 + t) * S5W + g * 16 + 4 * q4;
                const f32x4 u = *(const f32x4*)(UB + off), y0 = *(const f32x4*)(YS5 + off), y1 = *(const f32x4*)(YS5 + (size_t)MT * S5W + off), dk = *(const f32x4*)(s5_d + g * 16 + 4 * q4);
                const f32x4 y = dk * u + y0 + y1;
                const float g0 = gelu_tanh(y[0]), g1 = gelu_tanh(y[1]), g2 = gelu_tanh(y[2]), g3 = gelu_tanh(y[3]);
                u32x2 w; w.x = cvt_pk_bf16(g0, g1); w.y = cvt_pk_bf16(g2, g3); *(u32x2*)(Y5 + off) = w;
                *(unsigned*)(Y58 + off) = pk_fp8x4(g0 * S_Y5, g1 * S_Y5, g2 * S_Y5, g3 * S_Y5); }
        }
    }
    GRID_BAR();

    if constexpr ((PHASE_MASK >> 4) & 1)
    {
        { ListOrder S{}; if (wg < 192) { S.n = 1; S.pm0 = wg % 24; S.pn0 = wg / 24; }
          pg8::Gemm g{(const bf16*)Y58, (const bf16*)WGLU8, MT, S5W, S5W / 2}; EpiGlu E{Y5, SZB, b_glu, AB8, 1.0f / (S_Y5 * S_WGLU)};
          pg8::gemm_phase<EpiGlu, ListOrder, true, true, true>(lds, g, S, E); }
        __syncthreads();
        { ListOrder S{}; if (wg >= 192) { const int t0 = 2 * (wg - 192); S.n = 2; S.pm0 = t0 % 24; S.pn0 = t0 / 24; S.pm1 = (t0 + 1) % 24; S.pn1 = (t0 + 1) / 24; }
          else if (wg < 160) { const int t0 = 128 + wg; S.n = 1; S.pm0 = t0 % 24; S.pn0 = t0 / 24; }
          pg8::Gemm g{(const bf16*)CQN8, (const bf16*)WUQ8, MT, 3072, QL / 2}; EpiStore E{Q, 3072, 1.0f / S_WUQ};
          pg8::gemm_phase<EpiStore, ListOrder, true, true, true>(lds, g, S, E); }
        __syncthreads();
        const int id0 = (wg >= 160) ? 3 * (wg - 160) : 288 + wg, nid = (wg >= 160) ? 3 : 1;
        { ListOrder S{}; int n = 0;
          for (int k = 0; k < nid; ++k) { const int id = id0 + k; if (id < 224) { const int pm = id % 28, pn = id / 28; if (n == 0) { S.pm0 = pm; S.pn0 = pn; } else if (n == 1) { S.pm1 = pm; S.pn1 = pn; } else { S.pm2 = pm; S.pn2 = pn; } ++n; } }
          S.n = n;
          pg8::Gemm g{(const bf16*)CKV8, (const bf16*)WK8, NKV, 2048, KVL / 2}; EpiStore E{KN, 2048, 1.0f / S_WKV};
          pg8::gemm_phase<EpiStore, ListOrder, true, true, true>(lds, g, S, E); }
        __syncthreads();
        { ListOrder S{}; int n = 0;
          for (int k = 0; k < nid; ++k) { const int id = id0 + k - 224; if (id >= 0) { const int pm = id % 8, pn = id / 8; if (n == 0) { S.pm0 = pm; S.pn0 = pn; } else if (n == 1) { S.pm1 = pm; S.pn1 = pn; } else { S.pm2 = pm; S.pn2 = pn; } ++n; } }
          S.n = n;
          pg8::Gemm g{(const bf16*)WV8, (const bf16*)CKV8, 2048, NKV, KVL / 2}; EpiStore E{VT, NKV, 1.0f / S_WKV};
          pg8::gemm_phase<EpiStore, ListOrder, true, true, true>(lds, g, S, E); }
    }
    GRID_BAR();

    if constexpr ((PHASE_MASK >> 5) & 1)
    {
        for (int rnd = 0; rnd < 2; ++rnd) {
            int qrow0, h, nt, nt1, key1, key2, rope_t0;
            if (wg < 128) { if (rnd) break; const int b = wg >> 6, hq = wg & 63; h = hq >> 2; const int qb = hq & 3;
                qrow0 = NP + b * 1024 + qb * 256; nt = 24; nt1 = 16; key1 = NP + b * 1024; key2 = MT + b * 512; rope_t0 = qb * 256; }
            else { const int uid = (wg - 128) * 2 + rnd; if (uid >= 256) break; const int b = uid >> 4; h = uid & 15;
                qrow0 = b * 256; nt = 4; nt1 = 4; key1 = b * 256; key2 = 0; rope_t0 = -1; }
            attn_unit(Q, KN, KPEB, VT, SZA, AB8, qrow0, h, nt, nt1, key1, key2, rope_t0, lds, tid, wave, lane);
            __syncthreads();
        }
    }
    GRID_BAR();

    if constexpr ((PHASE_MASK >> 6) & 1)
    {
        const int x = wg & 7, i = wg >> 3, pl = i & 3, cl = i >> 2;
        const pg8::Gemm g6{(const bf16*)AB8, (const bf16*)WPAB8, MT, DM, DM / 2}; const EpiMerge E6{SGA, SGB, MG8, S_MG / (S_AB * S_WP)};
        const pg8::Gemm g7{(const bf16*)MG8, (const bf16*)WO8, MT, DM, DM / 2}; const EpiOut E7{x_prompt, x_sample, gatev, out, 1.0f / (S_MG * S_WO)};
        { ListOrder S{}; S.n = 1; S.pm0 = 4 * (x >> 1) + pl; S.pn0 = 8 * (x & 1) + cl;
          pg8::gemm_phase<EpiMerge, ListOrder, true, true, true>(lds, g6, S, E6); }
        GRID_BAR();
        if (x < 4) { ListOrder S{}; S.n = 1; S.pm0 = 16 + 4 * (x >> 1) + pl; S.pn0 = 8 * (x & 1) + cl;
          pg8::gemm_phase<EpiMerge, ListOrder, true, true, true>(lds, g6, S, E6); }
        else { const int y = x - 4; ListOrder S{}; S.n = 1; S.pm0 = 4 * (y >> 1) + pl; S.pn0 = 8 * (y & 1) + cl;
          pg8::gemm_phase<EpiOut, ListOrder, true, true, true>(lds, g7, S, E7); }
        GRID_BAR();
        { ListOrder S{}; S.n = 1; S.pm0 = 8 + 4 * (x >> 1) + pl; S.pn0 = 8 * (x & 1) + cl;
          pg8::gemm_phase<EpiOut, ListOrder, true, true, true>(lds, g7, S, E7); }
    }
    GRID_BAR();

    if constexpr ((PHASE_MASK >> 8) & 1)
    for (int row = gw; row < MT; row += NGW) {
        float* zr = out + (size_t)row * DM;
        f32x4 v[16]; float s = 0.f;
#pragma unroll
        for (int j = 0; j < 16; ++j) { v[j] = *(const f32x4*)(zr + 4 * lane + 256 * j); s += (v[j][0] + v[j][1]) + (v[j][2] + v[j][3]); }
        const float mean = wave_sum(s) * (1.0f / DM); float s2 = 0.f;
#pragma unroll
        for (int j = 0; j < 16; ++j) { v[j] = v[j] - mean; s2 += (v[j][0] * v[j][0] + v[j][1] * v[j][1]) + (v[j][2] * v[j][2] + v[j][3] * v[j][3]); }
        const float rstd = 1.0f / sqrtf(wave_sum(s2) * (1.0f / DM) + LN_EPS);
#pragma unroll
        for (int j = 0; j < 16; ++j) { const int col = 4 * lane + 256 * j; const f32x4 gg = *(const f32x4*)(ln_g + col), bb = *(const f32x4*)(ln_b + col);
            *(f32x4*)(zr + col) = v[j] * rstd * gg + bb; }
    }
}

#undef x_prompt
#undef x_sample
#undef cache_ckv
#undef cache_kpe
#undef st_re
#undef st_im
#undef c_in
#undef c_ctx
#undef w_ada
#undef b_ada
#undef w_in
#undef g_qn
#undef w_uq
#undef g_kvn
#undef w_ukv
#undef s5_a_re
#undef s5_a_im
#undef s5_log_dt
#undef s5_b_re
#undef s5_b_im
#undef s5_c_re
#undef s5_c_im
#undef s5_d
#undef w_glu
#undef b_glu
#undef w_pa
#undef w_pb
#undef w_o
#undef ln_g
#undef ln_b
#undef out
#undef modp
#undef gatev
#undef WIN8
#undef WINB
#undef WUQ8
#undef WK8
#undef WV8
#undef WGLU8
#undef WPAB8
#undef WO8
#undef H8
#undef H
#undef CQ
#undef CKVR
#undef KPE
#undef UB
#undef SZA
#undef SZB
#undef SGA
#undef SGB
#undef CQN8
#undef CKV8
#undef KPEB
#undef Q
#undef KN
#undef VT
#undef YS5
#undef Y5
#undef Y58
#undef AB8
#undef MG8
extern "C" void kernel_launch(void* const* d_in, const int* in_sizes, int n_in, void* d_out, int out_size, void* d_ws, size_t ws_size, hipStream_t stream) {
    static int grid = 0;
    if (grid == 0) {
        if (n_in != 30 || ws_size < WS_END) { fprintf(stderr, "kernel_launch: need 30 inputs and %zu bytes of workspace; got %d, %zu\n", (size_t)WS_END, n_in, ws_size); grid = -1; return; }
        int dev = 0, cus = 0, per_cu = 0;
        hipGetDevice(&dev); hipDeviceGetAttribute(&cus, hipDeviceAttributeMultiprocessorCount, dev);
        if (hipFuncSetAttribute((const void*)hybrid_fwd, hipFuncAttributeMaxDynamicSharedMemorySize, LDS_BYTES) != hipSuccess) { fprintf(stderr, "kernel_launch: hipFuncSetAttribute failed\n"); grid = -1; return; }
        hipOccupancyMaxActiveBlocksPerMultiprocessor(&per_cu, (const void*)hybrid_fwd, NTHR, LDS_BYTES);
        (void)hipGetLastError();
        if (per_cu < 1) { fprintf(stderr, "kernel_launch: occupancy query says %d blocks per CU\n", per_cu); per_cu = 1; }
        grid = cus;
        if (grid != 256) { fprintf(stderr, "kernel_launch: built for a 256-CU device (got %d)\n", cus); grid = -1; return; }
    }
    if (grid < 0) return;
    if (hipMemsetAsync((char*)d_ws + WS_CTL, 0, CTL_ZERO_BYTES, stream) != hipSuccess) { fprintf(stderr, "kernel_launch: memset failed\n"); return; }
    Params p{};
    for (int i = 0; i < 30; ++i) p.in[i] = (const float*)d_in[i];
    p.out = (float*)d_out; p.ws = (unsigned char*)d_ws;
    void* args[] = {&p};
    hipError_t e = hipLaunchCooperativeKernel((const void*)hybrid_fwd, dim3(grid), dim3(NTHR), args, LDS_BYTES, stream);
    if (e != hipSuccess) fprintf(stderr, "cooperative launch failed: %s (grid %d)\n", hipGetErrorString(e), grid);
}
```

Baseline: 1.276 ms.

## Move weight conversion into idle GEMM workgroups, tune S5 scan, softmax and combine

Moves most of the fp8 weight conversion (w_uq, w_ukv, w_glu, w_pa, w_pb, w_o) out of phase 0 and onto workgroups left idle during the phase-2 input projection. This shortens the serial prologue. It also simplifies S5 scan addressing so the direction-dependent index reversal is done once per lane rather than per step. Online softmax now skips rescaling when the running max does not change in any lane, and uses the raw exp2 builtin with a fused scale. The S5 combine loop is batched into unrolled groups with a remapped XCD-aware workgroup id. Kernel arguments are now read through a kernarg helper, and repeat macros are added for profiling.

```diff
diff --git a/kernel.hip b/kernel.hip
--- a/kernel.hip
+++ b/kernel.hip
@@ -220,6 +220,10 @@
 constexpr size_t O_Y = 0, O_CKV = (size_t)MT * DM, O_KPE = O_CKV + (size_t)NP * KVL, O_SRE = O_KPE + (size_t)NP * RD, O_SIM = O_SRE + 16 * 2 * 128 * 64;
 
 constexpr int LDS_BYTES = 147456;
+#ifndef REPEAT_MASK
+#define REPEAT_MASK 0
+#endif
+#define NREP(k) (((REPEAT_MASK >> (k)) & 1) ? 2 : 1)
 #ifndef PHASE_MASK
 #define PHASE_MASK 0x1ff
 #endif
@@ -444,13 +448,16 @@
     float xr = 0.f, xi = 0.f;
     if (h0re) { xr = h0re[lane]; xi = h0im[lane]; }
     const int nch = L >> 4;
-    const float* ucol = ub + (size_t)g * 16 + 8 * (fq & 1);
+    const int tl = d ? (15 - fr) : fr;
+    const float* ucol = ub + (size_t)g * 16 + 8 * (fq & 1) + (size_t)(row0 + tl) * S5W;
+    const int ystep = d ? -S5W : S5W;
+    float* ycol = ys + (size_t)(row0 + (d ? 15 - 4 * fq : 4 * fq)) * S5W + g * 16 + fr;
     f32x4 un0, un1;
-    { const int t0 = d ? (L - 16) : 0; const float* up = ucol + (size_t)(row0 + t0 + fr) * S5W; un0 = *(const f32x4*)up; un1 = *(const f32x4*)(up + 4); }
+    { const int t0 = d ? (L - 16) : 0; const float* up = ucol + (size_t)t0 * S5W; un0 = *(const f32x4*)up; un1 = *(const f32x4*)(up + 4); }
     for (int ch = 0; ch < nch; ++ch) {
         const int t0 = d ? (L - 16 - 16 * ch) : 16 * ch;
         const f32x4 u0 = un0, u1 = un1;
-        if (ch + 1 < nch) { const int t1 = d ? (t0 - 16) : (t0 + 16); const float* up = ucol + (size_t)(row0 + t1 + fr) * S5W; un0 = *(const f32x4*)up; un1 = *(const f32x4*)(up + 4); }
+        if (ch + 1 < nch) { const int t1 = d ? (t0 - 16) : (t0 + 16); const float* up = ucol + (size_t)t1 * S5W; un0 = *(const f32x4*)up; un1 = *(const f32x4*)(up + 4); }
         float uu[8] = {u0[0], u0[1], u0[2], u0[3], u1[0], u1[1], u1[2], u1[3]};
         if (fq >= 2) {
 #pragma unroll
@@ -468,22 +475,21 @@
         }
         LDS_WAIT();
 #pragma unroll
-        for (int jj = 0; jj < 4; ++jj) { const int j = d ? (3 - jj) : jj;
+        for (int j = 0; j < 4; ++j) {
             const f32x4 vr = *(const LAS f32x4*)(BuS + lane * 20 + 4 * j), vi = *(const LAS f32x4*)(BuS + 1280 + lane * 20 + 4 * j);
 #pragma unroll
-            for (int ii = 0; ii < 4; ++ii) { const int i = d ? (3 - ii) : ii;
+            for (int i = 0; i < 4; ++i) {
                 const float nr = fmaf(abr, xr, fmaf(-abi, xi, vr[i])), ni = fmaf(abr, xi, fmaf(abi, xr, vi[i]));
                 xr = nr; xi = ni;
-                const int t = 4 * j + i;
-                *(LAS unsigned short*)(Xs + t * 272 + lane * 2) = (unsigned short)f2bf(xr);
-                *(LAS unsigned short*)(Xs + t * 272 + 128 + lane * 2) = (unsigned short)f2bf(xi); } }
+                *(LAS unsigned short*)(Xs + (4 * j + i) * 272 + lane * 2) = (unsigned short)f2bf(xr);
+                *(LAS unsigned short*)(Xs + (4 * j + i) * 272 + 128 + lane * 2) = (unsigned short)f2bf(xi); } }
         LDS_WAIT();
         f32x4 y = {0.f, 0.f, 0.f, 0.f};
 #pragma unroll
         for (int ks = 0; ks < 4; ++ks) { const bf16x8 xa = *(const LAS bf16x8*)(Xs + fr * 272 + (32 * ks + 8 * fq) * 2);
             y = __builtin_amdgcn_mfma_f32_16x16x32_bf16(xa, Cf[ks], y, 0, 0, 0); }
-        float* yp = ys + (size_t)(row0 + t0 + 4 * fq) * S5W + g * 16 + fr;
-        yp[0] = y[0]; yp[S5W] = y[1]; yp[2 * S5W] = y[2]; yp[3 * S5W] = y[3];
+        float* yp = ycol + (size_t)t0 * S5W;
+        yp[0] = y[0]; yp[ystep] = y[1]; yp[2 * ystep] = y[2]; yp[3 * ystep] = y[3];
         LDS_WAIT();
     }
     if (fre) { fre[lane] = xr; fim[lane] = xi; }
@@ -553,17 +559,20 @@
         for (int qb = 0; qb < 2; ++qb) {
             float mx = -1e30f;
 #pragma unroll
-            for (int kb4 = 0; kb4 < 4; ++kb4) { s[qb][kb4] = s[qb][kb4] * SC; mx = fmaxf(mx, fmaxf(fmaxf(s[qb][kb4][0], s[qb][kb4][1]), fmaxf(s[qb][kb4][2], s[qb][kb4][3]))); }
+            for (int kb4 = 0; kb4 < 4; ++kb4) mx = fmaxf(mx, fmaxf(fmaxf(s[qb][kb4][0], s[qb][kb4][1]), fmaxf(s[qb][kb4][2], s[qb][kb4][3])));
             mx = fmaxf(mx, __shfl_xor(mx, 16)); mx = fmaxf(mx, __shfl_xor(mx, 32));
-            const float mnew = fmaxf(mrun[qb], mx), alpha = exp2f(mrun[qb] - mnew); mrun[qb] = mnew;
+            const float mnew = fmaxf(mrun[qb], mx * SC);
+            if (__builtin_amdgcn_ballot_w64(mnew > mrun[qb]) != 0ull) {
+                const float alpha = __builtin_amdgcn_exp2f(mrun[qb] - mnew); mrun[qb] = mnew; lrun[qb] *= alpha;
+#pragma unroll
+                for (int db = 0; db < 8; ++db) oacc[qb][db] = oacc[qb][db] * alpha;
+            }
             float ps = 0.f;
 #pragma unroll
             for (int kb4 = 0; kb4 < 4; ++kb4) {
 #pragma unroll
-                for (int i = 0; i < 4; ++i) { const float p = exp2f(s[qb][kb4][i] - mnew); s[qb][kb4][i] = p; ps += p; } }
-            lrun[qb] = lrun[qb] * alpha + ps;
-#pragma unroll
-            for (int db = 0; db < 8; ++db) oacc[qb][db] = oacc[qb][db] * alpha;
+                for (int i = 0; i < 4; ++i) { const float p = __builtin_amdgcn_exp2f(fmaf(s[qb][kb4][i], SC, -mnew)); s[qb][kb4][i] = p; ps += p; } }
+            lrun[qb] += ps;
 #pragma unroll
             for (int kk = 0; kk < 2; ++kk) { u32x4 w; w.x = cvt_pk_bf16(s[qb][2 * kk][0], s[qb][2 * kk][1]); w.y = cvt_pk_bf16(s[qb][2 * kk][2], s[qb][2 * kk][3]);
                 w.z = cvt_pk_bf16(s[qb][2 * kk + 1][0], s[qb][2 * kk + 1][1]); w.w = cvt_pk_bf16(s[qb][2 * kk + 1][2], s[qb][2 * kk + 1][3]);
@@ -666,36 +675,6 @@
 };
 struct Params { const float* in[30]; float* out; unsigned char* ws; };
 
-#define x_prompt (P.in[0])
-#define x_sample (P.in[1])
-#define cache_ckv (P.in[2])
-#define cache_kpe (P.in[3])
-#define st_re (P.in[4])
-#define st_im (P.in[5])
-#define c_in (P.in[6])
-#define c_ctx (P.in[7])
-#define w_ada (P.in[8])
-#define b_ada (P.in[9])
-#define w_in (P.in[10])
-#define g_qn (P.in[11])
-#define w_uq (P.in[12])
-#define g_kvn (P.in[13])
-#define w_ukv (P.in[14])
-#define s5_a_re (P.in[15])
-#define s5_a_im (P.in[16])
-#define s5_log_dt (P.in[17])
-#define s5_b_re (P.in[18])
-#define s5_b_im (P.in[19])
-#define s5_c_re (P.in[20])
-#define s5_c_im (P.in[21])
-#define s5_d (P.in[22])
-#define w_glu (P.in[23])
-#define b_glu (P.in[24])
-#define w_pa (P.in[25])
-#define w_pb (P.in[26])
-#define w_o (P.in[27])
-#define ln_g (P.in[28])
-#define ln_b (P.in[29])
 #define out (P.out)
 #define modp ((float*)(P.ws + WS_MODP))
 #define gatev ((float*)(P.ws + WS_MOD))
@@ -728,6 +707,7 @@
 #define Y58 ((unsigned char*)(P.ws + WS_Y58))
 #define AB8 ((unsigned char*)(P.ws + WS_AB8))
 #define MG8 ((unsigned char*)(P.ws + WS_MG8))
+__device__ __forceinline__ const float* kin(int i) { unsigned off = 8u * (unsigned)i; asm volatile("" : "+s"(off)); return *(const float* const __attribute__((address_space(4)))*)((const char __attribute__((address_space(4)))*)__builtin_amdgcn_kernarg_segment_ptr() + off); }
 __global__ void __launch_bounds__(NTHR, 2) hybrid_fwd(Params P) {
     extern __shared__ __attribute__((aligned(16))) unsigned char lds_raw[];
     LAS unsigned char* lds = (LAS unsigned char*)lds_raw;
@@ -741,25 +721,23 @@
     const XcdBarrier xbar = xcd_barrier_post((unsigned*)(P.ws + WS_CTL) + 1024, bst);
 #define GRID_BAR() xcd_barrier(xbar)
 
+    for (int rep_ = 0; rep_ < NREP(0); ++rep_) {
     if constexpr ((PHASE_MASK >> 0) & 1)
     {
+        const float* const cache_ckv = kin(2);
+        const float* const cache_kpe = kin(3);
+        const float* const c_in = kin(6);
+        const float* const c_ctx = kin(7);
+        const float* const w_ada = kin(8);
+        const float* const w_in = kin(10);
         LAS float* scr = (LAS float*)(lds + wave * 16640);
-        constexpr int I_IN = 64 * 249, I_UQ = 16 * 48, I_UKV = 8 * 64, I_GLU = 32 * 32, I_PA = 32 * 64, I_PB = 32 * 64, I_O = 64 * 64;
-        constexpr int NITEMS = I_IN + I_UQ + I_UKV + I_GLU + I_PA + I_PB + I_O;
-        for (int it = gw; it < NITEMS; it += NGW) {
-            int r = it;
-            if (r < I_IN) { const int kb = r / 249, nb = r % 249, n0 = 64 * nb;
-                int dr;
-                if (n0 < 1024) dr = 2816 + n0; else if (n0 < 1536) dr = n0 - 1024; else if (n0 < 1600) dr = 512 + (n0 - 1536); else if (n0 < 3648) dr = 3840 + (n0 - 1600);
-                else if (n0 < 5696) dr = 768 + (n0 - 3648); else if (n0 < 7744) dr = 5888 + (n0 - 5696); else if (n0 < 11840) dr = 7936 + (n0 - 7744); else dr = 12032 + (n0 - 11840);
-                p0_tile(w_in, INC, 64 * kb, n0, WIN8, (dr < 2816) ? WINB : nullptr, S_WIN, DM, dr, 0, scr, lane); continue; } r -= I_IN;
-            if (r < I_UQ) { const int kb = r / 48, nb = r % 48; p0_tile(w_uq, 3072, 64 * kb, 64 * nb, WUQ8, nullptr, S_WUQ, QL, 64 * nb, 0, scr, lane); continue; } r -= I_UQ;
-            if (r < I_UKV) { const int kb = r / 64, nb = r % 64, hh = nb >> 2, jj = nb & 3;
-                p0_tile(w_ukv, 4096, 64 * kb, 64 * nb, (jj < 2) ? WK8 : WV8, nullptr, S_WKV, KVL, hh * 128 + (jj & 1) * 64, 0, scr, lane); continue; } r -= I_UKV;
-            if (r < I_GLU) { const int kb = r / 32, nb = r % 32; p0_tile(w_glu, S5W, 64 * kb, 64 * nb, WGLU8, nullptr, S_WGLU, S5W, 64 * nb, 0, scr, lane); continue; } r -= I_GLU;
-            if (r < I_PA) { const int kb = r / 64, nb = r % 64; p0_tile(w_pa, DM, 64 * kb, 64 * nb, WPAB8, nullptr, S_WP, DM, 64 * nb, 0, scr, lane); continue; } r -= I_PA;
-            if (r < I_PB) { const int kb = r / 64, nb = r % 64; p0_tile(w_pb, DM, 64 * kb, 64 * nb, WPAB8, nullptr, S_WP, DM, 64 * nb, MLAW, scr, lane); continue; } r -= I_PB;
-            { const int kb = r / 64, nb = r % 64; p0_tile(w_o, DM, 64 * kb, 64 * nb, WO8, nullptr, S_WO, DM, 64 * nb, 0, scr, lane); }
+        constexpr int I_IN = 64 * 249;
+        for (int it = gw; it < I_IN; it += NGW) {
+            const int kb = it / 249, nb = it % 249, n0 = 64 * nb;
+            int dr;
+            if (n0 < 1024) dr = 2816 + n0; else if (n0 < 1536) dr = n0 - 1024; else if (n0 < 1600) dr = 512 + (n0 - 1536); else if (n0 < 3648) dr = 3840 + (n0 - 1600);
+            else if (n0 < 5696) dr = 768 + (n0 - 3648); else if (n0 < 7744) dr = 5888 + (n0 - 5696); else if (n0 < 11840) dr = 7936 + (n0 - 7744); else dr = 12032 + (n0 - 11840);
+            p0_tile(w_in, INC, 64 * kb, n0, WIN8, (dr < 2816) ? WINB : nullptr, S_WIN, DM, dr, 0, scr, lane);
         }
         for (int i = wg * NTHR + tid; i < (1024 * KVL) / 4; i += G * NTHR) { const f32x4 v = *(const f32x4*)(cache_ckv + 4 * (size_t)i);
             *(unsigned*)(CKV8 + (size_t)MT * KVL + 4 * (size_t)i) = pk_fp8x4(v[0], v[1], v[2], v[3]); }
@@ -786,9 +764,14 @@
         }
     }
     grid.sync();
-
+    }
+
+    for (int rep_ = 0; rep_ < NREP(1); ++rep_) {
     if constexpr ((PHASE_MASK >> 1) & 1)
     {
+        const float* const x_prompt = kin(0);
+        const float* const x_sample = kin(1);
+        const float* const b_ada = kin(9);
         { const int i = wg * NTHR + tid; if (i < 3 * DM) { const int cnd = i / DM, col = i % DM; float s = b_ada[2 * DM + col];
 #pragma unroll
                 for (int kc = 0; kc < 5; ++kc) s += modp[((size_t)kc * 3 + cnd) * 12288 + 2 * DM + col];
@@ -823,7 +806,9 @@
         }
     }
     GRID_BAR();
-
+    }
+
+    for (int rep_ = 0; rep_ < NREP(2); ++rep_) {
     if constexpr ((PHASE_MASK >> 2) & 1)
     {
         { pg8::Gemm g{(const bf16*)H8, (const bf16*)(WIN8 + (size_t)2816 * DM), MT, INP - 2816, DM / 2}; pg8::StaticOrder S; S.init(MT, INP - 2816, G, wg);
@@ -837,11 +822,51 @@
         { pg8::Gemm g{H, WINB, NP, 2816, DM}; pg8::StaticOrder S; S.init(NP, 2816, G, (wg + 200) % G);
           EpiIn E{CQ, CKVR, KPE, UB, SZA, SZB, SGA, SGB, 0, 0, 1.0f};
           pg8::gemm_phase<EpiIn, pg8::StaticOrder, true, true, false>(lds, g, S, E); }
+        {
+            constexpr int I_UQ = 16 * 48, I_UKV = 8 * 64, I_GLU = 32 * 32, I_PA = 32 * 64, I_PB = 32 * 64, I_O = 64 * 64;
+            static_assert(I_UQ + I_UKV + I_GLU + I_PA + I_PB + I_O == 24 * 192 + 56 * 105 + 8, "conversion items vs the idle-workgroup split");
+            int cstart = 0, ccnt = 0;
+            if (wg >= 232) { cstart = (wg - 232) * 192; ccnt = 192; }
+            else if (wg < 56) { cstart = 24 * 192 + wg * 105 + (wg < 8 ? wg : 8); ccnt = 105 + (wg < 8 ? 1 : 0); }
+            if (ccnt) {
+                const float* const w_uq = kin(12); const float* const w_ukv = kin(14); const float* const w_glu = kin(23);
+                const float* const w_pa = kin(25); const float* const w_pb = kin(26); const float* const w_o = kin(27);
+                LAS float* scr = (LAS float*)(lds + wave * 16640);
+                for (int ii = wave; ii < ccnt; ii += NWAVES) {
+                    int r = cstart + ii;
+                    if (r < I_UQ) { const int kb = r / 48, nb = r % 48; p0_tile(w_uq, 3072, 64 * kb, 64 * nb, WUQ8, nullptr, S_WUQ, QL, 64 * nb, 0, scr, lane); continue; } r -= I_UQ;
+                    if (r < I_UKV) { const int kb = r / 64, nb = r % 64, hh = nb >> 2, jj = nb & 3;
+                        p0_tile(w_ukv, 4096, 64 * kb, 64 * nb, (jj < 2) ? WK8 : WV8, nullptr, S_WKV, KVL, hh * 128 + (jj & 1) * 64, 0, scr, lane); continue; } r -= I_UKV;
+                    if (r < I_GLU) { const int kb = r / 32, nb = r % 32; p0_tile(w_glu, S5W, 64 * kb, 64 * nb, WGLU8, nullptr, S_WGLU, S5W, 64 * nb, 0, scr, lane); continue; } r -= I_GLU;
+                    if (r < I_PA) { const int kb = r / 64, nb = r % 64; p0_tile(w_pa, DM, 64 * kb, 64 * nb, WPAB8, nullptr, S_WP, DM, 64 * nb, 0, scr, lane); continue; } r -= I_PA;
+                    if (r < I_PB) { const int kb = r / 64, nb = r % 64; p0_tile(w_pb, DM, 64 * kb, 64 * nb, WPAB8, nullptr, S_WP, DM, 64 * nb, MLAW, scr, lane); continue; } r -= I_PB;
+                    { const int kb = r / 64, nb = r % 64; p0_tile(w_o, DM, 64 * kb, 64 * nb, WO8, nullptr, S_WO, DM, 64 * nb, 0, scr, lane); }
+                }
+            }
+        }
     }
     GRID_BAR();
-
+    }
+
+    for (int rep_ = 0; rep_ < NREP(3); ++rep_) {
     if constexpr ((PHASE_MASK >> 3) & 1)
     {
+        const float* const st_re = kin(4);
+        const float* const st_im = kin(5);
+        const float* const g_qn = kin(11);
+        const float* const g_kvn = kin(13);
+        const float* const s5_a_re = kin(15);
+        const float* const s5_a_im = kin(16);
+        const float* const s5_log_dt = kin(17);
+        const float* const s5_b_re = kin(18);
+        const float* const s5_b_im = kin(19);
+        const float* const s5_c_re = kin(20);
+        const float* const s5_c_im = kin(21);
+        const float* const s5_d = kin(22);
+#ifndef RMSREP
+#define RMSREP 1
+#endif
+        for (int rrep_ = 0; rrep_ < RMSREP; ++rrep_)
         for (int row = gw; row < MT; row += NGW) {
             {
                 f32x4 v[4]; float s = 0.f;
@@ -871,36 +896,56 @@
                 KPEB[(size_t)row * RD + lane] = (bf16)f2bf(o);
             }
         }
+        const int vcu = (wg & 7) * (G >> 3) + (wg >> 3);
         LAS unsigned char* wl = lds + wave * S5_WLDS;
+#ifndef S5REP
+#define S5REP 1
+#endif
+        for (int s5rep_ = 0; s5rep_ < S5REP; ++s5rep_)
         if (wave < 2) {
-            const int id = wg * 2 + wave;
+            const int id = vcu * 2 + wave;
             if (id < 512) { const int b = id >> 8, g = (id & 255) >> 1, d = id & 1;
                 s5_task(UB, YS5 + (size_t)d * MT * S5W, NP + b * 1024, 1024, g, d, s5_a_re, s5_a_im, s5_log_dt, s5_b_re, s5_b_im, s5_c_re, s5_c_im,
                         st_re + ((size_t)(b * 2 + d) * 128 + g) * 64, st_im + ((size_t)(b * 2 + d) * 128 + g) * 64, nullptr, nullptr, wl, lane); }
         } else {
-            for (int j = 0; j < 3; ++j) { const int pid = wg * 6 + (wave - 2) + 1536 * j;
+            for (int j = 0; j < 3; ++j) { const int pid = vcu * 6 + (wave - 2) + 1536 * j;
                 if (pid < 4096) { const int d = pid & 1, pgi = pid >> 1, b = pgi >> 7, g = pgi & 127;
                     s5_task(UB, YS5 + (size_t)d * MT * S5W, b * 256, 256, g, d, s5_a_re, s5_a_im, s5_log_dt, s5_b_re, s5_b_im, s5_c_re, s5_c_im,
                             nullptr, nullptr, out + O_SRE + ((size_t)(b * 2 + d) * 128 + g) * 64, out + O_SIM + ((size_t)(b * 2 + d) * 128 + g) * 64, wl, lane); } }
         }
         VM_WAIT();
         __syncthreads();
-        for (int pi = 0; pi < 10; ++pi) {
-            int row0, L, g;
-            if (pi == 0) { if (wg >= 256) continue; row0 = NP + (wg >> 7) * 1024; L = 1024; g = wg & 127; }
-            else { const int pp = (pi - 1) % 3, j = (pi - 1) / 3; const int pgi = wg * 3 + pp + 768 * j; if (pgi >= 2048) continue; row0 = (pgi >> 7) * 256; L = 256; g = pgi & 127; }
-            for (int it = tid; it < L * 4; it += NTHR) { const int t = it >> 2, q4 = it & 3; const size_t off = (size_t)(row0 + t) * S5W + g * 16 + 4 * q4;
-                const f32x4 u = *(const f32x4*)(UB + off), y0 = *(const f32x4*)(YS5 + off), y1 = *(const f32x4*)(YS5 + (size_t)MT * S5W + off), dk = *(const f32x4*)(s5_d + g * 16 + 4 * q4);
-                const f32x4 y = dk * u + y0 + y1;
-                const float g0 = gelu_tanh(y[0]), g1 = gelu_tanh(y[1]), g2 = gelu_tanh(y[2]), g3 = gelu_tanh(y[3]);
-                u32x2 w; w.x = cvt_pk_bf16(g0, g1); w.y = cvt_pk_bf16(g2, g3); *(u32x2*)(Y5 + off) = w;
-                *(unsigned*)(Y58 + off) = pk_fp8x4(g0 * S_Y5, g1 * S_Y5, g2 * S_Y5, g3 * S_Y5); }
+        {
+            constexpr int CB = 6;
+            auto item_off = [&](int q, size_t& off, int& dcol) -> bool {
+                int row0, g, it;
+                if (q < 8) { if (vcu >= 256) return false; row0 = NP + (vcu >> 7) * 1024; g = vcu & 127; it = q * NTHR + tid; }
+                else { const int r = q - 8, pr2 = r >> 1, pp = pr2 % 3, j = pr2 / 3; const int pgi = vcu * 3 + pp + 768 * j; if (pgi >= 2048) return false; row0 = (pgi >> 7) * 256; g = pgi & 127; it = (r & 1) * NTHR + tid; }
+                const int t = it >> 2, q4 = it & 3; dcol = g * 16 + 4 * q4; off = (size_t)(row0 + t) * S5W + dcol; return true; };
+#ifndef CMBREP
+#define CMBREP 1
+#endif
+            for (int crep_ = 0; crep_ < CMBREP; ++crep_)
+            for (int q0 = 0; q0 < 26; q0 += CB) {
+                f32x4 uu[CB], ya[CB], yb[CB], dk[CB]; size_t offs[CB]; bool ok[CB];
+#pragma unroll
+                for (int e = 0; e < CB; ++e) { int dcol = 0; offs[e] = 0; ok[e] = (q0 + e < 26) && item_off(q0 + e, offs[e], dcol);
+                    if (ok[e]) { uu[e] = *(const f32x4*)(UB + offs[e]); ya[e] = *(const f32x4*)(YS5 + offs[e]); yb[e] = *(const f32x4*)(YS5 + (size_t)MT * S5W + offs[e]); dk[e] = *(const f32x4*)(s5_d + dcol); } }
+#pragma unroll
+                for (int e = 0; e < CB; ++e) if (ok[e]) { const f32x4 y = dk[e] * uu[e] + ya[e] + yb[e];
+                    const float g0 = gelu_tanh(y[0]), g1 = gelu_tanh(y[1]), g2 = gelu_tanh(y[2]), g3 = gelu_tanh(y[3]);
+                    u32x2 w; w.x = cvt_pk_bf16(g0, g1); w.y = cvt_pk_bf16(g2, g3); *(u32x2*)(Y5 + offs[e]) = w;
+                    *(unsigned*)(Y58 + offs[e]) = pk_fp8x4(g0 * S_Y5, g1 * S_Y5, g2 * S_Y5, g3 * S_Y5); }
+            }
         }
     }
     GRID_BAR();
-
+    }
+
+    for (int rep_ = 0; rep_ < NREP(4); ++rep_) {
     if constexpr ((PHASE_MASK >> 4) & 1)
     {
+        const float* const b_glu = kin(24);
         { ListOrder S{}; if (wg < 192) { S.n = 1; S.pm0 = wg % 24; S.pn0 = wg / 24; }
           pg8::Gemm g{(const bf16*)Y58, (const bf16*)WGLU8, MT, S5W, S5W / 2}; EpiGlu E{Y5, SZB, b_glu, AB8, 1.0f / (S_Y5 * S_WGLU)};
           pg8::gemm_phase<EpiGlu, ListOrder, true, true, true>(lds, g, S, E); }
@@ -924,7 +969,9 @@
           pg8::gemm_phase<EpiStore, ListOrder, true, true, true>(lds, g, S, E); }
     }
     GRID_BAR();
-
+    }
+
+    for (int rep_ = 0; rep_ < NREP(5); ++rep_) {
     if constexpr ((PHASE_MASK >> 5) & 1)
     {
         for (int rnd = 0; rnd < 2; ++rnd) {
@@ -938,9 +985,12 @@
         }
     }
     GRID_BAR();
+    }
 
     if constexpr ((PHASE_MASK >> 6) & 1)
     {
+        const float* const x_prompt = kin(0);
+        const float* const x_sample = kin(1);
         const int x = wg & 7, i = wg >> 3, pl = i & 3, cl = i >> 2;
         const pg8::Gemm g6{(const bf16*)AB8, (const bf16*)WPAB8, MT, DM, DM / 2}; const EpiMerge E6{SGA, SGB, MG8, S_MG / (S_AB * S_WP)};
         const pg8::Gemm g7{(const bf16*)MG8, (const bf16*)WO8, MT, DM, DM / 2}; const EpiOut E7{x_prompt, x_sample, gatev, out, 1.0f / (S_MG * S_WO)};
@@ -958,6 +1008,9 @@
     GRID_BAR();
 
     if constexpr ((PHASE_MASK >> 8) & 1)
+    {
+        const float* const ln_g = kin(28);
+        const float* const ln_b = kin(29);
     for (int row = gw; row < MT; row += NGW) {
         float* zr = out + (size_t)row * DM;
         f32x4 v[16]; float s = 0.f;
@@ -971,38 +1024,9 @@
         for (int j = 0; j < 16; ++j) { const int col = 4 * lane + 256 * j; const f32x4 gg = *(const f32x4*)(ln_g + col), bb = *(const f32x4*)(ln_b + col);
             *(f32x4*)(zr + col) = v[j] * rstd * gg + bb; }
     }
-}
-
-#undef x_prompt
-#undef x_sample
-#undef cache_ckv
-#undef cache_kpe
-#undef st_re
-#undef st_im
-#undef c_in
-#undef c_ctx
-#undef w_ada
-#undef b_ada
-#undef w_in
-#undef g_qn
-#undef w_uq
-#undef g_kvn
-#undef w_ukv
-#undef s5_a_re
-#undef s5_a_im
-#undef s5_log_dt
-#undef s5_b_re
-#undef s5_b_im
-#undef s5_c_re
-#undef s5_c_im
-#undef s5_d
-#undef w_glu
-#undef b_glu
-#undef w_pa
-#undef w_pb
-#undef w_o
-#undef ln_g
-#undef ln_b
+    }
+}
+
 #undef out
 #undef modp
 #undef gatev
```

New measurement: 1.232 ms. 1.04x faster.
